# Optimization experiments

Hardware: AMD Instinct MI355X
Metric: run time of the kernel (lower is better)

## Reference

```python
"""Hybrid diffusion / flow-matching backbone: 4 interleaved layers over latent tokens with an un-noised context prefix.

Layer i uses token mixer (i mod 2): 0 -> chunked gMLP spatial gating unit, 1 -> bidirectional S5 diagonal SSM.
Every token mixer is followed by a dense SwiGLU FFN. Every sub-layer is pre-normalised with RMSNorm and modulated
adaLN-style (shift, scale, gate) from SiLU(c) for latent tokens and from SiLU(c_ctx) for context tokens, using the
same per-layer linear map. Context tokens pass through the same layer weights and read only context tokens; latent
S5 scans start from the final context scan state of their own direction.

Inputs:  x (BATCH, SEQ, D_MODEL), c (BATCH, D_MODEL), ctx (BATCH, CTX_LEN, D_MODEL), c_ctx (D_MODEL,), weights.
Output:  latent stream (BATCH, SEQ, D_MODEL) after the final RMSNorm.
"""
import math
import jax
import jax.numpy as jnp
from jax import lax

D_MODEL = 2048
BATCH = 2
SEQ = 8192
DEPTH = 4

GRID_W = 64
CTX_LEN = 256
N_MIXERS = 2
CHUNK = 128
GM_WIDTH = 2 * D_MODEL
GM_HEADS = 16
GM_HEAD_DIM = GM_WIDTH // GM_HEADS
S5_WIDTH = D_MODEL
S5_GROUP = 16
S5_GROUPS = S5_WIDTH // S5_GROUP
S5_STATE = 64
FFN_HIDDEN = -(-8 * D_MODEL // (3 * 256)) * 256
N_GM_LAYERS = (DEPTH + 1) // 2
N_S5_LAYERS = DEPTH // 2
EPS = 1e-6


def rmsnorm(x, g):
    xf = x.astype(jnp.float32)
    y = xf * lax.rsqrt(jnp.mean(xf * xf, axis=-1, keepdims=True) + EPS)
    return (y * g.astype(jnp.float32)).astype(x.dtype)


def layernorm(x, g, b):
    xf = x.astype(jnp.float32)
    mu = jnp.mean(xf, axis=-1, keepdims=True)
    xc = xf - mu
    var = jnp.mean(xc * xc, axis=-1, keepdims=True)
    y = xc * lax.rsqrt(var + EPS) * g.astype(jnp.float32) + b.astype(jnp.float32)
    return y.astype(x.dtype)


def adaln(cond, w, b):
    m = jax.nn.silu(cond) @ w + b
    return jnp.split(m, 6, axis=-1)


def modulate(h, shift, scale):
    return h * (1 + scale) + shift


def sincos_2d(L):
    """Fixed 2D sin-cos absolute embedding of the latent grid, (L, D_MODEL)."""
    rows = L // GRID_W
    r, col = jnp.meshgrid(jnp.arange(rows, dtype=jnp.float32),
                          jnp.arange(GRID_W, dtype=jnp.float32), indexing='ij')
    r = r.reshape(-1)
    col = col.reshape(-1)
    q = D_MODEL // 4
    omega = 1.0 / (10000.0 ** (jnp.arange(q, dtype=jnp.float32) / q))

    def emb(p):
        ang = p[:, None] * omega[None, :]
        return jnp.concatenate([jnp.sin(ang), jnp.cos(ang)], axis=-1)

    return jnp.concatenate([emb(r), emb(col)], axis=-1)


def swiglu(h, w1, w3, w2):
    return (jax.nn.silu(h @ w1) * (h @ w3)) @ w2


def gmlp_mixer(h, w_in, ln_g, ln_b, w_s, b_s, w_out):
    """Chunked spatial gating unit: u * (W_s v + b), W_s per head group over CHUNK positions (bidirectional)."""
    bsz, L, _ = h.shape
    z = jax.nn.gelu(h @ w_in)
    u, v = jnp.split(z, 2, axis=-1)
    v = layernorm(v, ln_g, ln_b)
    n_chunks = L // CHUNK
    vc = v.reshape(bsz, n_chunks, CHUNK, GM_HEADS, GM_HEAD_DIM)
    s = jnp.einsum('hij,bcjhd->bcihd', w_s, vc) + b_s.T[None, None, :, :, None]
    return (u * s.reshape(bsz, L, GM_WIDTH)) @ w_out


def s5_discretize(a_re, a_im, log_dt, b_re, b_im):
    """Zero-order hold: A_bar = exp(dt A), B_bar = (A_bar - 1) / A * B. Per-group step size."""
    A = lax.complex(a_re.astype(jnp.float32), a_im.astype(jnp.float32))
    dt = jnp.exp(log_dt.astype(jnp.float32))[:, None]
    dtA = A * dt
    a_bar = jnp.exp(dtA)
    Bm = lax.complex(b_re.astype(jnp.float32), b_im.astype(jnp.float32))
    b_bar = ((a_bar - 1) / A)[..., None] * Bm
    return (dtA, a_bar, b_bar)


def _linrec_combine(e1, e2):
    a1, b1 = e1
    a2, b2 = e2
    return a1 * a2, a2 * b1 + b2


def s5_scan(u, h0, dtA, a_bar, b_bar, c_re, c_im, emit):
    """One-direction S5 scan. u (B, L, G, Q) float32, h0 (B, G, P) complex64.
    Associative scan over positions within CHUNK-sized blocks, state carried between blocks.
    Returns (Re(C h) of shape (B, L, G, Q) or None, final state (B, G, P))."""
    bsz, L = u.shape[0], u.shape[1]
    n_chunks = L // CHUNK
    uc = jnp.moveaxis(u.reshape(bsz, n_chunks, CHUNK, S5_GROUPS, S5_GROUP), 1, 0)
    decay = jnp.exp(jnp.arange(1, CHUNK + 1, dtype=jnp.float32)[:, None, None] * dtA)
    br, bi = jnp.real(b_bar), jnp.imag(b_bar)
    cr, ci = c_re.astype(jnp.float32), c_im.astype(jnp.float32)

    def body(h, uk):
        bu = lax.complex(jnp.einsum('gpq,btgq->btgp', br, uk),
                         jnp.einsum('gpq,btgq->btgp', bi, uk))
        a = jnp.broadcast_to(a_bar, bu.shape)
        _, hs = lax.associative_scan(_linrec_combine, (a, bu), axis=1)
        hs = hs + decay * h[:, None]
        y = (jnp.einsum('gqp,btgp->btgq', cr, jnp.real(hs))
             - jnp.einsum('gqp,btgp->btgq', ci, jnp.imag(hs))) if emit else None
        return hs[:, -1], y

    h_final, ys = lax.scan(body, h0, uc)
    y = jnp.moveaxis(ys, 0, 1).reshape(bsz, L, S5_GROUPS, S5_GROUP) if emit else None
    return y, h_final


def s5_readout(y_fwd, y_bwd, u, d, w_glu, dtype):
    """Sum of directions + D*u, then GELU and full GLU output projection."""
    y = y_fwd + y_bwd + u * d.astype(jnp.float32).reshape(S5_GROUPS, S5_GROUP)
    z = jax.nn.gelu(y.reshape(y.shape[0], y.shape[1], S5_WIDTH)).astype(dtype)
    a, g = jnp.split(z @ w_glu, 2, axis=-1)
    return a * jax.nn.sigmoid(g)


def s5_mixer(hl, hc, w_in, a_re, a_im, log_dt, b_re, b_im, c_re, c_im, d, w_glu, ctx_out):
    """Bidirectional S5 over context (alone) and latent (initialised from context final states).
    hl (B, L, D), hc (B, CTX_LEN, D). Per-direction params indexed [0]=forward, [1]=backward."""
    dirs = [s5_discretize(a_re[k], a_im[k], log_dt[k], b_re[k], b_im[k]) + (c_re[k], c_im[k])
            for k in range(2)]

    def proj(h):
        return (h @ w_in).astype(jnp.float32).reshape(h.shape[0], h.shape[1], S5_GROUPS, S5_GROUP)

    uc = proj(hc)
    ul = proj(hl)
    h0 = jnp.zeros((hc.shape[0], S5_GROUPS, S5_STATE), jnp.complex64)
    y_cf, h_cf = s5_scan(uc, h0, *dirs[0], ctx_out)
    y_cb, h_cb = s5_scan(uc[:, ::-1], h0, *dirs[1], ctx_out)
    y_lf, _ = s5_scan(ul, h_cf, *dirs[0], True)
    y_lb, _ = s5_scan(ul[:, ::-1], h_cb, *dirs[1], True)
    out_l = s5_readout(y_lf, y_lb[:, ::-1], ul, d, w_glu, hl.dtype)
    out_c = s5_readout(y_cf, y_cb[:, ::-1], uc, d, w_glu, hc.dtype) if ctx_out else None
    return out_l, out_c


def setup_inputs(seed: int = 0) -> dict:
    key = jax.random.key(seed)
    ks = jax.random.split(key, 32)
    f32 = jnp.float32
    D, F, EA, EB = D_MODEL, FFN_HIDDEN, GM_WIDTH, S5_WIDTH
    G, P, Q = S5_GROUPS, S5_STATE, S5_GROUP
    nrm = lambda k, shape, s: jax.random.normal(k, shape, f32) * s
    a_im = jnp.broadcast_to(math.pi * jnp.arange(P, dtype=f32), (N_S5_LAYERS, 2, G, P))
    return {
        "x": nrm(ks[0], (BATCH, SEQ, D), 1.0),
        "c": nrm(ks[1], (BATCH, D), 1.0),
        "ctx": nrm(ks[2], (BATCH, CTX_LEN, D), 1.0),
        "c_ctx": nrm(ks[3], (D,), 1.0),
        "ada_w": nrm(ks[4], (DEPTH, D, 6 * D), 0.5 * D ** -0.5),
        "ada_b": nrm(ks[5], (DEPTH, 6 * D), 0.01),
        "norm1_g": 1.0 + nrm(ks[6], (DEPTH, D), 0.02),
        "norm2_g": 1.0 + nrm(ks[7], (DEPTH, D), 0.02),
        "ffn_w1": nrm(ks[8], (DEPTH, D, F), D ** -0.5),
        "ffn_w3": nrm(ks[9], (DEPTH, D, F), D ** -0.5),
        "ffn_w2": nrm(ks[10], (DEPTH, F, D), F ** -0.5),
        "gm_w_in": nrm(ks[11], (N_GM_LAYERS, D, 2 * EA), D ** -0.5),
        "gm_ln_g": 1.0 + nrm(ks[12], (N_GM_LAYERS, EA), 0.02),
        "gm_ln_b": nrm(ks[13], (N_GM_LAYERS, EA), 0.02),
        "gm_w_s": nrm(ks[14], (N_GM_LAYERS, GM_HEADS, CHUNK, CHUNK), CHUNK ** -0.5),
        "gm_b_s": 1.0 + nrm(ks[15], (N_GM_LAYERS, GM_HEADS, CHUNK), 0.1),
        "gm_w_out": nrm(ks[16], (N_GM_LAYERS, EA, D), EA ** -0.5),
        "s5_w_in": nrm(ks[17], (N_S5_LAYERS, D, EB), D ** -0.5),
        "s5_a_re": -0.5 * jnp.exp(nrm(ks[18], (N_S5_LAYERS, 2, G, P), 0.05)),
        "s5_a_im": a_im,
        "s5_log_dt": jax.random.uniform(ks[19], (N_S5_LAYERS, 2, G), f32,
                                        math.log(1e-3), math.log(1e-1)),
        "s5_b_re": nrm(ks[20], (N_S5_LAYERS, 2, G, P, Q), (2 * Q) ** -0.5),
        "s5_b_im": nrm(ks[21], (N_S5_LAYERS, 2, G, P, Q), (2 * Q) ** -0.5),
        "s5_c_re": nrm(ks[22], (N_S5_LAYERS, 2, G, Q, P), P ** -0.5),
        "s5_c_im": nrm(ks[23], (N_S5_LAYERS, 2, G, Q, P), P ** -0.5),
        "s5_d": nrm(ks[24], (N_S5_LAYERS, EB), 1.0),
        "s5_w_glu": nrm(ks[25], (N_S5_LAYERS, EB, 2 * D), EB ** -0.5),
        "final_g": 1.0 + nrm(ks[26], (D,), 0.02),
    }


def reference(x, c, ctx, c_ctx, ada_w, ada_b, norm1_g, norm2_g, ffn_w1, ffn_w3, ffn_w2,
              gm_w_in, gm_ln_g, gm_ln_b, gm_w_s, gm_b_s, gm_w_out,
              s5_w_in, s5_a_re, s5_a_im, s5_log_dt, s5_b_re, s5_b_im, s5_c_re, s5_c_im, s5_d, s5_w_glu,
              final_g):
    L = x.shape[1]
    h = x + sincos_2d(L).astype(x.dtype)[None]
    hc = ctx
    s5_layers = [i for i in range(DEPTH) if i % N_MIXERS == 1]
    last_s5 = s5_layers[-1] if s5_layers else -1
    cond_l = c[:, None, :]
    cond_c = c_ctx[None, None, :]
    for i in range(DEPTH):
        ctx_read = i <= last_s5
        ctx_carry = i < last_s5
        j = i // N_MIXERS
        sh1, sc1, g1, sh2, sc2, g2 = adaln(cond_l, ada_w[i], ada_b[i])
        hin = modulate(rmsnorm(h, norm1_g[i]), sh1, sc1)
        if ctx_read:
            csh1, csc1, cg1, csh2, csc2, cg2 = adaln(cond_c, ada_w[i], ada_b[i])
            cin = modulate(rmsnorm(hc, norm1_g[i]), csh1, csc1)
        if i % N_MIXERS == 0:
            gm = (gm_w_in[j], gm_ln_g[j], gm_ln_b[j], gm_w_s[j], gm_b_s[j], gm_w_out[j])
            h = h + g1 * gmlp_mixer(hin, *gm)
            if ctx_carry:
                hc = hc + cg1 * gmlp_mixer(cin, *gm)
        else:
            out_l, out_c = s5_mixer(hin, cin, s5_w_in[j], s5_a_re[j], s5_a_im[j], s5_log_dt[j],
                                    s5_b_re[j], s5_b_im[j], s5_c_re[j], s5_c_im[j], s5_d[j],
                                    s5_w_glu[j], ctx_carry)
            h = h + g1 * out_l
            if ctx_carry:
                hc = hc + cg1 * out_c
        h = h + g2 * swiglu(modulate(rmsnorm(h, norm2_g[i]), sh2, sc2), ffn_w1[i], ffn_w3[i], ffn_w2[i])
        if ctx_carry:
            hc = hc + cg2 * swiglu(modulate(rmsnorm(hc, norm2_g[i]), csh2, csc2),
                                   ffn_w1[i], ffn_w3[i], ffn_w2[i])
    return rmsnorm(h, final_g)
```

## Files before the change

### kernel.hip

```cpp
#include <hip/hip_runtime.h>
#include <cstdio>
#include <cstdint>
namespace pg8 {
#define PG8_LAS __attribute__((address_space(3)))
typedef unsigned short bf16_t;
typedef short bf16x8 __attribute__((ext_vector_type(8)));
typedef float f32x4 __attribute__((ext_vector_type(4)));
typedef unsigned u32x4 __attribute__((ext_vector_type(4)));
constexpr int BM = 256, BK = 64, HALF = 128, HTB = HALF * BK * 2  , STAGE_BYTES = 8 * HTB, NXCD = 8, WGM = 8;

__host__ __device__ __forceinline__ int lds_byte(int r, int c) { const int st = (r >> 4) * 2 + (c >> 5), rr = r & 15, cc = c & 31, ob = rr * 64 + cc * 2; return st * 1024 + (ob ^ (((ob >> 9) & 1) << 5)); }
__host__ __device__ __forceinline__ void stage_rc(int b, int& R, int& C) { const int st = b / 1024, sb = b % 1024, swz = sb ^ (((sb >> 9) & 1) << 5); R = (st >> 1) * 16 + swz / 64; C = (st & 1) * 32 + (swz % 64) / 2; }
__host__ __device__ __forceinline__ int perm32(int rho) { const int n = rho >> 4, i = rho & 15; return 8 * (i >> 2) + 4 * n + (i & 3); }

struct Unit { int pm, pn; };
struct Gemm { const bf16_t* A; const bf16_t* Bt; int M, N, K; int lda; };

struct StaticOrder {
    int nM, nN, nwg, G, c;
    __host__ __device__ void init(int M, int N, int G_, int c_) { nM = M / BM; nN = N / BM; nwg = nM * nN; G = G_; c = c_; }
    __host__ __device__ bool next(int i, Unit& u) const {
        const long L = (long)i * G + c; if (L >= nwg) return false;
        int wgid = (int)L; { const int q = nwg / NXCD, r = nwg % NXCD, xcd = wgid % NXCD, off = wgid / NXCD; wgid = (xcd < r ? xcd * (q + 1) : r * (q + 1) + (xcd - r) * q) + off; }
        const int nig = WGM * nN, gid = wgid / nig, fm = gid * WGM, gsz = (nM - fm) < WGM ? (nM - fm) : WGM;
        u.pm = fm + ((wgid % nig) % gsz); u.pn = (wgid % nig) / gsz; return true;
    }
    __device__ __forceinline__ void a_ready(const Unit&) const {}
    __device__ __forceinline__ void done(const Unit&) const {}
};

__device__ __forceinline__ unsigned cvt_pk_bf16(float lo, float hi) { unsigned r; asm volatile("v_cvt_pk_bf16_f32 %0, %1, %2" : "=v"(r) : "v"(lo), "v"(hi)); return r; }
typedef float f32x2 __attribute__((ext_vector_type(2)));
__device__ __forceinline__ f32x2 gelu_pk(f32x2 v) {
    const f32x2 av = __builtin_elementwise_abs(v), d = av * 0.2316418882f + 1.0f;
    f32x2 t; t.x = __builtin_amdgcn_rcpf(d.x); t.y = __builtin_amdgcn_rcpf(d.y);
    f32x2 q = t * 0.5307027145f + (-0.7265760135f); q = q * t + 0.7107068705f; q = q * t + (-0.142248368f); q = q * t + 0.127414796f; q = q * t;
    const f32x2 s = (v * v) * (-0.72134752044f);
    f32x2 e; e.x = __builtin_amdgcn_exp2f(s.x); e.y = __builtin_amdgcn_exp2f(s.y);
    const f32x2 m = v * (q * e), r = v - m;
    f32x2 o; o.x = v.x < 0.f ? m.x : r.x; o.y = v.y < 0.f ? m.y : r.y; return o;
}


__device__ __forceinline__ float sigmoid_f(float x) { return __builtin_amdgcn_rcpf(1.0f + __builtin_amdgcn_exp2f(-1.44269504f * x)); }
__device__ __forceinline__ float silu_f(float x) { return x * sigmoid_f(x); }
__device__ __forceinline__ float gelu_tanh_f(float x) { const float u = x * (1.0f + 0.044715f * x * x); return x * __builtin_amdgcn_rcpf(1.0f + __builtin_amdgcn_exp2f(-2.30220820f * u)); }
__device__ __forceinline__ int row_set(int pm) { return pm < 32 ? 0 : (pm < 64 ? 1 : 2); }

struct EpiPlainBf16 {
    static constexpr bool PERM = true, AFTER_DRAIN = false;
    bf16_t* O; int ldc;
    __device__ __forceinline__ void operator()(const f32x4 (&acc)[2][2][4][2], const Unit& u, int wr, int wc, int fr, int fq) const {
        const int row0 = u.pm * BM + wr * 64 + fr, col0 = u.pn * BM + wc * 32 + 8 * fq;
#pragma unroll
        for (int ai = 0; ai < 2; ++ai)
#pragma unroll
            for (int m = 0; m < 4; ++m) { bf16_t* rowp = O + (size_t)(row0 + ai * HALF + m * 16) * ldc + col0;
#pragma unroll
                for (int bj = 0; bj < 2; ++bj) { const f32x4 v0 = acc[ai][bj][m][0], v1 = acc[ai][bj][m][1];
                    u32x4 w; w.x = cvt_pk_bf16(v0[0], v0[1]); w.y = cvt_pk_bf16(v0[2], v0[3]); w.z = cvt_pk_bf16(v1[0], v1[1]); w.w = cvt_pk_bf16(v1[2], v1[3]);
                    *(u32x4*)(rowp + bj * HALF) = w; } }
    }
};
struct EpiG1 {
    static constexpr bool PERM = true, AFTER_DRAIN = false;
    bf16_t* U; bf16_t* V; float* vstat;
    __device__ __forceinline__ void operator()(const f32x4 (&acc)[2][2][4][2], const Unit& u, int wr, int wc, int fr, int fq) const {
        const bool isv = u.pn >= 16;
        const int row0 = u.pm * BM + wr * 64 + fr, col0 = (u.pn & 15) * BM + wc * 32 + 8 * fq;
        bf16_t* base = isv ? V : U;
#pragma unroll
        for (int ai = 0; ai < 2; ++ai)
#pragma unroll
            for (int m = 0; m < 4; ++m) { const int row = row0 + ai * HALF + m * 16; bf16_t* rowp = base + (size_t)row * 4096 + col0; float s = 0.f, ss = 0.f;
#pragma unroll
                for (int bj = 0; bj < 2; ++bj) { f32x4 v0 = acc[ai][bj][m][0], v1 = acc[ai][bj][m][1];
#pragma unroll
                    for (int e = 0; e < 4; ++e) { v0[e] = gelu_tanh_f(v0[e]); v1[e] = gelu_tanh_f(v1[e]); s += v0[e] + v1[e]; ss += v0[e] * v0[e] + v1[e] * v1[e]; }
                    u32x4 w; w.x = cvt_pk_bf16(v0[0], v0[1]); w.y = cvt_pk_bf16(v0[2], v0[3]); w.z = cvt_pk_bf16(v1[0], v1[1]); w.w = cvt_pk_bf16(v1[2], v1[3]);
                    *(u32x4*)(rowp + bj * HALF) = w; }
                if (isv) { s += __shfl_xor(s, 16); s += __shfl_xor(s, 32); ss += __shfl_xor(ss, 16); ss += __shfl_xor(ss, 32);
                    if (fq == 0) { f32x2 o; o.x = s; o.y = ss; *(f32x2*)(vstat + ((size_t)row * 64 + (u.pn - 16) * 4 + wc) * 2) = o; } } }
    }
};
struct EpiResid {
    static constexpr bool PERM = false, AFTER_DRAIN = false;
    float* H; const float* gate;
    __device__ __forceinline__ void operator()(const f32x4 (&acc)[2][2][4][2], const Unit& u, int wr, int wc, int fr, int fq) const {
        const int row0 = u.pm * BM + wr * 64 + fr, col0 = u.pn * BM + wc * 32 + 4 * fq;
        const float* g = gate + row_set(u.pm) * (6 * 2048) + col0;
        f32x4 gv[2][2];
#pragma unroll
        for (int bj = 0; bj < 2; ++bj)
#pragma unroll
            for (int n = 0; n < 2; ++n) gv[bj][n] = *(const f32x4*)(g + bj * HALF + n * 16);
#pragma unroll
        for (int ai = 0; ai < 2; ++ai)
#pragma unroll
            for (int m = 0; m < 4; ++m) { float* rowp = H + (size_t)(row0 + ai * HALF + m * 16) * 2048 + col0;
#pragma unroll
                for (int bj = 0; bj < 2; ++bj)
#pragma unroll
                    for (int n = 0; n < 2; ++n) { f32x4* p = (f32x4*)(rowp + bj * HALF + n * 16); *p = *p + gv[bj][n] * acc[ai][bj][m][n]; } }
    }
};
struct EpiSwiGLU {
    static constexpr bool PERM = true, AFTER_DRAIN = false;
    bf16_t* O;
    __device__ __forceinline__ void operator()(const f32x4 (&acc)[2][2][4][2], const Unit& u, int wr, int wc, int fr, int fq) const {
        const int row0 = u.pm * BM + wr * 64 + fr, col0 = u.pn * HALF + wc * 32 + 8 * fq;
#pragma unroll
        for (int ai = 0; ai < 2; ++ai)
#pragma unroll
            for (int m = 0; m < 4; ++m) { bf16_t* rowp = O + (size_t)(row0 + ai * HALF + m * 16) * 5632 + col0;
                f32x4 a0 = acc[ai][0][m][0], a1 = acc[ai][0][m][1]; const f32x4 b0 = acc[ai][1][m][0], b1 = acc[ai][1][m][1];
#pragma unroll
                for (int e = 0; e < 4; ++e) { a0[e] = silu_f(a0[e]) * b0[e]; a1[e] = silu_f(a1[e]) * b1[e]; }
                u32x4 w; w.x = cvt_pk_bf16(a0[0], a0[1]); w.y = cvt_pk_bf16(a0[2], a0[3]); w.z = cvt_pk_bf16(a1[0], a1[1]); w.w = cvt_pk_bf16(a1[2], a1[3]);
                *(u32x4*)rowp = w; }
    }
};
struct EpiGluResid {
    static constexpr bool PERM = false, AFTER_DRAIN = false;
    float* H; const float* gate;
    __device__ __forceinline__ void operator()(const f32x4 (&acc)[2][2][4][2], const Unit& u, int wr, int wc, int fr, int fq) const {
        const int row0 = u.pm * BM + wr * 64 + fr, col0 = u.pn * HALF + wc * 32 + 4 * fq;
        const float* g = gate + row_set(u.pm) * (6 * 2048) + col0;
        f32x4 gv[2];
#pragma unroll
        for (int n = 0; n < 2; ++n) gv[n] = *(const f32x4*)(g + n * 16);
#pragma unroll
        for (int ai = 0; ai < 2; ++ai)
#pragma unroll
            for (int m = 0; m < 4; ++m) { float* rowp = H + (size_t)(row0 + ai * HALF + m * 16) * 2048 + col0;
#pragma unroll
                for (int n = 0; n < 2; ++n) { const f32x4 a = acc[ai][0][m][n], gg = acc[ai][1][m][n]; f32x4 o;
#pragma unroll
                    for (int e = 0; e < 4; ++e) o[e] = a[e] * sigmoid_f(gg[e]);
                    f32x4* p = (f32x4*)(rowp + n * 16); *p = *p + gv[n] * o; } }
    }
};

struct GroupOrder {
    int G, c;
    __host__ __device__ void init(int G_, int c_) { G = G_; c = c_; }
    __host__ __device__ bool next(int i, Unit& u) const { const int L = i * G + c; if (L >= 512) return false; u.pm = L; u.pn = L >> 2; return true; }
    __device__ __forceinline__ void a_ready(const Unit&) const {}
    __device__ __forceinline__ void done(const Unit&) const {}
};
struct EpiS5In {
    static constexpr bool PERM = true, AFTER_DRAIN = false;
    bf16_t* XL; bf16_t* XC;
    __device__ __forceinline__ void operator()(const f32x4 (&acc)[2][2][4][2], const Unit& u, int wr, int wc, int fr, int fq) const {
        const int row0 = u.pm * BM + wr * 64 + fr;
#pragma unroll
        for (int ai = 0; ai < 2; ++ai)
#pragma unroll
            for (int m = 0; m < 4; ++m) { const int row = row0 + ai * HALF + m * 16;
#pragma unroll
                for (int bj = 0; bj < 2; ++bj) { const int col0 = u.pn * BM + bj * HALF + wc * 32 + 8 * fq, g = col0 >> 4, q0 = col0 & 15;
                    bf16_t* dst = row < 16384 ? XL + ((size_t)(g * 1024 + (row >> 4)) * 512 + 16 * (row & 15) + q0)
                                              : XC + ((size_t)(g * 32 + ((row - 16384) >> 4)) * 512 + 16 * (row & 15) + q0);
                    const f32x4 v0 = acc[ai][bj][m][0], v1 = acc[ai][bj][m][1];
                    u32x4 w; w.x = cvt_pk_bf16(v0[0], v0[1]); w.y = cvt_pk_bf16(v0[2], v0[3]); w.z = cvt_pk_bf16(v1[0], v1[1]); w.w = cvt_pk_bf16(v1[2], v1[3]);
                    *(u32x4*)dst = w; } }
    }
};
struct EpiS5State {
    static constexpr bool PERM = true, AFTER_DRAIN = false;
    bf16_t* SL;
    __device__ __forceinline__ void operator()(const f32x4 (&acc)[2][2][4][2], const Unit& u, int wr, int wc, int fr, int fq) const {
        const int row0 = u.pm * BM + wr * 64 + fr, col0 = wc * 32 + 8 * fq;
#pragma unroll
        for (int ai = 0; ai < 2; ++ai)
#pragma unroll
            for (int m = 0; m < 4; ++m) { bf16_t* rowp = SL + (size_t)(row0 + ai * HALF + m * 16) * 256 + col0;
#pragma unroll
                for (int bj = 0; bj < 2; ++bj) { const f32x4 v0 = acc[ai][bj][m][0], v1 = acc[ai][bj][m][1];
                    u32x4 w; w.x = cvt_pk_bf16(v0[0], v0[1]); w.y = cvt_pk_bf16(v0[2], v0[3]); w.z = cvt_pk_bf16(v1[0], v1[1]); w.w = cvt_pk_bf16(v1[2], v1[3]);
                    *(u32x4*)(rowp + bj * HALF) = w; } }
    }
};
struct EpiS5Out {
    static constexpr bool PERM = true, AFTER_DRAIN = false;
    bf16_t* Z;
    __device__ __forceinline__ void operator()(const f32x4 (&acc)[2][2][4][2], const Unit& u, int wr, int wc, int fr, int fq) const {
        const int c0 = (u.pm & 3) * BM + wr * 64 + fr, g = u.pn;
#pragma unroll
        for (int ai = 0; ai < 2; ++ai)
#pragma unroll
            for (int m = 0; m < 4; ++m) { const int c = c0 + ai * HALF + m * 16;
#pragma unroll
                for (int bj = 0; bj < 2; ++bj) { const int n0 = bj * HALF + wc * 32 + 8 * fq, t = n0 >> 4, q0 = n0 & 15;
                    f32x4 v0 = acc[ai][bj][m][0], v1 = acc[ai][bj][m][1];
#pragma unroll
                    for (int e = 0; e < 4; ++e) { v0[e] = gelu_tanh_f(v0[e]); v1[e] = gelu_tanh_f(v1[e]); }
                    u32x4 w; w.x = cvt_pk_bf16(v0[0], v0[1]); w.y = cvt_pk_bf16(v0[2], v0[3]); w.z = cvt_pk_bf16(v1[0], v1[1]); w.w = cvt_pk_bf16(v1[2], v1[3]);
                    *(u32x4*)(Z + (size_t)(16 * c + t) * 2048 + 16 * g + q0) = w; } }
    }
};

template <class Epi, class Sched, bool ALIGN_EPI = false, bool SP2 = false>
__device__ __forceinline__ void gemm_phase(PG8_LAS unsigned char* lds, const Gemm g, const Sched& S, const Epi& E) {
    int tid_ = threadIdx.x; asm volatile("" : "+v"(tid_));
    const int tid = tid_, wid = __builtin_amdgcn_readfirstlane(tid >> 6), lane = tid & 63, wr = wid >> 2, wc = wid & 3, fr = lane & 15, fq = lane >> 4;
    const int K = g.K, nt = K / BK, lda = g.lda ? g.lda : K;
    unsigned voffA[2], voffB[2];
#pragma unroll
    for (int i = 0; i < 2; ++i) { int R, C; stage_rc(tid * 16 + i * 8192, R, C); const int Rb = Epi::PERM ? ((R & ~31) + perm32(R & 31)) : R;
        voffA[i] = (unsigned)(R * lda + C) * 2u; voffB[i] = (unsigned)(Rb * K + C) * 2u; }
    const size_t kstep = (size_t)(BK * 2);
    const size_t hstepB = (size_t)HALF * K * 2, hstepA = (size_t)HALF * lda * 2;
    const size_t tstepB = 2 * hstepB, tstepA = 2 * hstepA;
    const unsigned ldsw = (unsigned)wid * 1024u;
    const int aoff = lds_byte(wr * 64 + fr, fq * 8), boff = lds_byte(wc * 32 + fr, fq * 8);
#define PG8_SA(b, h) (((b) * 2 + (h)) * HTB)
#define PG8_SB(b, h) ((4 + (b) * 2 + (h)) * HTB)
#define PG8_STAGE(bufoff, gbase, voff) do { _Pragma("unroll") for (int _i = 0; _i < 2; ++_i) \
        __builtin_amdgcn_global_load_lds((const unsigned*)((const char*)(gbase) + (voff)[_i]), (PG8_LAS unsigned*)(lds + (bufoff) + ldsw + _i * 8192), 16, 0, 0); } while (0)
#define PG8_LDA(dst, b, h) do { _Pragma("unroll") for (int m = 0; m < 4; ++m) _Pragma("unroll") for (int k = 0; k < 2; ++k) dst[m][k] = *(const PG8_LAS bf16x8*)(lds + PG8_SA(b, h) + aoff + m * 2048 + k * 1024); } while (0)
#define PG8_LDB(dst, b, h) do { _Pragma("unroll") for (int n = 0; n < 2; ++n) _Pragma("unroll") for (int k = 0; k < 2; ++k) dst[n][k] = *(const PG8_LAS bf16x8*)(lds + PG8_SB(b, h) + boff + n * 2048 + k * 1024); } while (0)
#define PG8_MMA(ai, bj, At, Bt) do { __builtin_amdgcn_s_setprio(1); _Pragma("unroll") for (int m = 0; m < 4; ++m) _Pragma("unroll") for (int n = 0; n < 2; ++n) _Pragma("unroll") for (int k = 0; k < 2; ++k) \
        acc[ai][bj][m][n] = __builtin_amdgcn_mfma_f32_16x16x32_bf16(Bt[n][k], At[m][k], acc[ai][bj][m][n], 0, 0, 0); __builtin_amdgcn_s_setprio(0); } while (0)
#define PG8_WAIT_V(n) asm volatile("s_waitcnt vmcnt(" #n ")" ::: "memory")
#define PG8_WAIT_L(n) asm volatile("s_waitcnt lgkmcnt(" #n ")" ::: "memory")
#define PG8_BAR __builtin_amdgcn_s_barrier()
#define PG8_SCHED __builtin_amdgcn_sched_barrier(0)
    Unit cur, nxt; int ui = 0;
    if (!S.next(0, cur)) return;
    f32x4 acc[2][2][4][2];
#pragma unroll
    for (int a = 0; a < 2; ++a)
#pragma unroll
        for (int b = 0; b < 2; ++b)
#pragma unroll
            for (int m = 0; m < 4; ++m)
#pragma unroll
                for (int n = 0; n < 2; ++n) acc[a][b][m][n] = (f32x4){0.f, 0.f, 0.f, 0.f};
    bf16x8 At[4][2], B0[2][2], B1[2][2];
    const char* cA = (const char*)g.A + (size_t)cur.pm * tstepA; const char* cB = (const char*)g.Bt + (size_t)cur.pn * tstepB;
    S.a_ready(cur);
    if constexpr (SP2) {
        PG8_STAGE(PG8_SB(0, 0), cB, voffB); PG8_STAGE(PG8_SB(0, 1), cB + hstepB, voffB); PG8_STAGE(PG8_SA(0, 0), cA, voffA); PG8_STAGE(PG8_SA(0, 1), cA + hstepA, voffA);
        if (wr == 1) PG8_BAR;
        PG8_WAIT_V(2); PG8_BAR;
        PG8_STAGE(PG8_SB(1, 0), cB + kstep, voffB); PG8_STAGE(PG8_SA(1, 0), cA + kstep, voffA); PG8_STAGE(PG8_SB(1, 1), cB + hstepB + kstep, voffB);
        PG8_WAIT_V(6); PG8_BAR;
    } else {
        PG8_STAGE(PG8_SB(0, 0), cB, voffB); PG8_STAGE(PG8_SA(0, 0), cA, voffA); PG8_STAGE(PG8_SB(0, 1), cB + hstepB, voffB); PG8_STAGE(PG8_SA(0, 1), cA + hstepA, voffA);
        if (wr == 1) PG8_BAR;
        PG8_WAIT_V(4); PG8_BAR;
        PG8_STAGE(PG8_SB(1, 0), cB + kstep, voffB); PG8_STAGE(PG8_SA(1, 0), cA + kstep, voffA); PG8_STAGE(PG8_SB(1, 1), cB + hstepB + kstep, voffB);
        PG8_WAIT_V(6); PG8_BAR;
    }
    for (;;) {
        const bool has_next = S.next(ui + 1, nxt);
        const char* nA = has_next ? (const char*)g.A + (size_t)nxt.pm * tstepA : cA; const char* nB = has_next ? (const char*)g.Bt + (size_t)nxt.pn * tstepB : cB;
#pragma unroll 1
        for (int t = 0; t < nt; t += 2) {
            const bool last = (t == nt - 2);
            const char* a1 = cA + (size_t)(t + 1) * kstep;
            const char* a2 = last ? nA : cA + (size_t)(t + 2) * kstep; const char* b2 = last ? nB : cB + (size_t)(t + 2) * kstep;
            const char* a3 = a2 + kstep; const char* b3 = b2 + kstep;
            if (last && has_next) S.a_ready(nxt);
            if constexpr (SP2) {
            PG8_LDB(B0, 0, 0); PG8_LDB(B1, 0, 1); PG8_SCHED; PG8_LDA(At, 0, 0); PG8_STAGE(PG8_SA(1, 1), a1 + hstepA, voffA);
            PG8_WAIT_V(8); PG8_WAIT_L(0); PG8_BAR; PG8_MMA(0, 0, At, B0); PG8_MMA(0, 1, At, B1); PG8_BAR; PG8_SCHED;
            PG8_LDA(At, 0, 1); PG8_STAGE(PG8_SB(0, 0), b2, voffB); PG8_STAGE(PG8_SB(0, 1), b2 + hstepB, voffB); PG8_STAGE(PG8_SA(0, 0), a2, voffA);
            PG8_WAIT_V(8); PG8_WAIT_L(0); PG8_BAR; PG8_MMA(1, 0, At, B0); PG8_MMA(1, 1, At, B1); PG8_BAR; PG8_SCHED;
            PG8_LDB(B0, 1, 0); PG8_LDB(B1, 1, 1); PG8_SCHED; PG8_LDA(At, 1, 0); PG8_STAGE(PG8_SA(0, 1), a2 + hstepA, voffA);
            PG8_WAIT_V(8); PG8_WAIT_L(0); PG8_BAR; PG8_MMA(0, 0, At, B0); PG8_MMA(0, 1, At, B1); PG8_BAR; PG8_SCHED;
            PG8_LDA(At, 1, 1); PG8_STAGE(PG8_SB(1, 0), b3, voffB); PG8_STAGE(PG8_SB(1, 1), b3 + hstepB, voffB); PG8_STAGE(PG8_SA(1, 0), a3, voffA);
            PG8_WAIT_V(8); PG8_WAIT_L(0); PG8_BAR; PG8_MMA(1, 0, At, B0); PG8_MMA(1, 1, At, B1); PG8_BAR; PG8_SCHED;
            } else {
            PG8_LDB(B0, 0, 0); PG8_SCHED; PG8_LDA(At, 0, 0); PG8_STAGE(PG8_SA(1, 1), a1 + hstepA, voffA);
            PG8_WAIT_L(8); PG8_BAR; PG8_WAIT_L(0); PG8_MMA(0, 0, At, B0); PG8_BAR; PG8_SCHED;
            PG8_LDB(B1, 0, 1); PG8_STAGE(PG8_SB(0, 0), b2, voffB);
            PG8_BAR; PG8_WAIT_L(0); PG8_MMA(0, 1, At, B1); PG8_BAR;
            PG8_LDA(At, 0, 1); PG8_STAGE(PG8_SA(0, 0), a2, voffA);
            PG8_BAR; PG8_WAIT_L(0); PG8_MMA(1, 0, At, B0); PG8_BAR; PG8_SCHED;
            PG8_STAGE(PG8_SB(0, 1), b2 + hstepB, voffB);
            PG8_WAIT_V(6); PG8_BAR; PG8_MMA(1, 1, At, B1); PG8_BAR;
            PG8_LDB(B0, 1, 0); PG8_SCHED; PG8_LDA(At, 1, 0); PG8_STAGE(PG8_SA(0, 1), a2 + hstepA, voffA);
            PG8_WAIT_L(8); PG8_BAR; PG8_WAIT_L(0); PG8_MMA(0, 0, At, B0); PG8_BAR; PG8_SCHED;
            PG8_LDB(B1, 1, 1); PG8_STAGE(PG8_SB(1, 0), b3, voffB);
            PG8_BAR; PG8_WAIT_L(0); PG8_MMA(0, 1, At, B1); PG8_BAR;
            PG8_LDA(At, 1, 1); PG8_STAGE(PG8_SA(1, 0), a3, voffA);
            PG8_BAR; PG8_WAIT_L(0); PG8_MMA(1, 0, At, B0); PG8_BAR; PG8_SCHED;
            PG8_STAGE(PG8_SB(1, 1), b3 + hstepB, voffB);
            PG8_WAIT_V(6); PG8_BAR; PG8_MMA(1, 1, At, B1); PG8_BAR;
            }
        }
        if constexpr (ALIGN_EPI) { if (wr == 0) PG8_BAR; }
        if constexpr (!Epi::AFTER_DRAIN) { E(acc, cur, wr, wc, fr, fq); S.done(cur); }
        if (!has_next) break;
#pragma unroll
        for (int a = 0; a < 2; ++a)
#pragma unroll
            for (int b = 0; b < 2; ++b)
#pragma unroll
                for (int m = 0; m < 4; ++m)
#pragma unroll
                    for (int n = 0; n < 2; ++n) acc[a][b][m][n] = (f32x4){0.f, 0.f, 0.f, 0.f};
        cur = nxt; cA = nA; cB = nB; ++ui;
        if constexpr (ALIGN_EPI) { if (wr == 1) PG8_BAR; }
    }
    PG8_WAIT_V(0);
    if constexpr (!ALIGN_EPI) { if (wr == 0) PG8_BAR; }
    PG8_BAR;
    if constexpr (Epi::AFTER_DRAIN) { E.fused(acc, cur, wr, wc, fr, fq, lds, wid, lane); S.done(cur); }
#undef PG8_SA
#undef PG8_SB
#undef PG8_STAGE
#undef PG8_LDA
#undef PG8_LDB
#undef PG8_MMA
#undef PG8_WAIT_V
#undef PG8_WAIT_L
#undef PG8_BAR
#undef PG8_SCHED
}
}

constexpr int NWAVES = 8, NTHR = NWAVES * 64;
constexpr int D = 2048, BATCH = 2, SEQ = 8192, ML = BATCH * SEQ, CTXL = 256, MC = BATCH * CTXL, M = ML + MC;
constexpr int FF = 5632, EA = 4096, NH = 16, HDIM = 256, CHUNK = 128, NCHUNK = M / CHUNK;
constexpr int SG = 128, SP = 64, SQ = 16;
constexpr int DEPTH = 4;
constexpr float EPS = 1e-6f;
static_assert(M % 256 == 0 && NCHUNK == 132, "row tiling");

constexpr size_t MiB = 1u << 20;
constexpr size_t WS_CTL = 0, CTL_ZERO_BYTES = 1 * MiB;
constexpr size_t WS_MOD = 1 * MiB;
constexpr size_t WS_S5A = 2 * MiB;
constexpr size_t WS_S5B = 3 * MiB;
constexpr size_t WS_WSB = 11 * MiB;
constexpr size_t WS_VSTAT = 12 * MiB;
constexpr size_t WS_WGIN = 32 * MiB;
constexpr size_t WS_WGOUT = 96 * MiB;
constexpr size_t WS_WF13 = 128 * MiB;
constexpr size_t WS_WF2 = 304 * MiB;
constexpr size_t WS_WSIN = 392 * MiB;
constexpr size_t WS_WGLU = 408 * MiB;
constexpr size_t WS_H = 440 * MiB;
constexpr size_t WS_XN = 572 * MiB;
constexpr size_t WS_BIG = 640 * MiB;
constexpr size_t WS_ZU = WS_BIG, WS_ZV = WS_BIG + 132 * MiB;
constexpr size_t WS_HID = WS_BIG;
constexpr size_t WS_SU = WS_BIG, WS_SZ = WS_BIG + 66 * MiB;
constexpr size_t WS_YF = WS_BIG + 132 * MiB, WS_YB = WS_BIG + 264 * MiB;
constexpr size_t WS_XL = WS_BIG, WS_XC = WS_BIG + 128 * MiB;
constexpr size_t WS_SL = WS_BIG + 132 * MiB, WS_SC = WS_BIG + 196 * MiB;
constexpr size_t WS_SZ2 = WS_BIG + 200 * MiB;
constexpr size_t WS_MOUTT = WS_BIG + 396 * MiB;
constexpr size_t WS_M2T = WS_MOUTT + 64 * MiB;
constexpr size_t WS_A16 = WS_M2T + 32 * MiB;
constexpr size_t WS_END = WS_A16 + 1 * MiB;
#ifndef S5_NAIVE
#define S5_NAIVE 0
#endif
constexpr size_t WS_Z = S5_NAIVE ? WS_SZ : WS_SZ2;
constexpr int CW_BAR = 4096;

constexpr int RING_OFF = 0, RING_BYTES = 131072;
constexpr int LDSCTL_OFF = RING_BYTES, MISC_OFF = LDSCTL_OFF + 320;
constexpr int LDS_BYTES = 147456;
static_assert(MISC_OFF + 128 <= LDS_BYTES, "LDS map");

#define GAS __attribute__((address_space(1)))
#define LAS __attribute__((address_space(3)))
typedef unsigned short bf16;
typedef unsigned v4u __attribute__((ext_vector_type(4)));
typedef unsigned v2u __attribute__((ext_vector_type(2)));
typedef float f32x4 __attribute__((ext_vector_type(4)));
typedef float f32x2 __attribute__((ext_vector_type(2)));
typedef float f32x16 __attribute__((ext_vector_type(16)));
typedef short bf16x8 __attribute__((ext_vector_type(8)));
typedef GAS unsigned gu32;
#define RLX_AGENT __ATOMIC_RELAXED, __HIP_MEMORY_SCOPE_AGENT
#define LDS_WAIT() asm volatile("s_waitcnt lgkmcnt(0)" ::: "memory")
__device__ __forceinline__ unsigned f2bf(float f) { unsigned u = __builtin_bit_cast(unsigned, f); return (u + 0x7fffu + ((u >> 16) & 1u)) >> 16; }
__device__ __forceinline__ unsigned pk2(float lo, float hi) { return f2bf(lo) | (f2bf(hi) << 16); }
__device__ __forceinline__ float bf2f(unsigned short b) { return __builtin_bit_cast(float, (unsigned)b << 16); }
__device__ __forceinline__ float wave_sum(float v) {
#pragma unroll
    for (int o = 1; o < 64; o <<= 1) v += __shfl_xor(v, o);
    return v;
}

#define XB_TMO      128
#define XB_XCNT(j)  (256  + 64 * (j))
#define XB_XSUB(j)  (1280 + 64 * (j))
#define XB_XGEN(j)  (2304 + 64 * (j))
#define XB_TOP      3328
#define XB_TOPGEN   3392
#define XCD_BAR_WORDS 3456
#define XB_SPIN_CAP (1u << 18)

__device__ __forceinline__ unsigned xb_ld(unsigned* p)              { return __hip_atomic_load(p, __ATOMIC_RELAXED, __HIP_MEMORY_SCOPE_AGENT); }
__device__ __forceinline__ unsigned xb_add(unsigned* p, unsigned v) { return __hip_atomic_fetch_add(p, v, __ATOMIC_RELAXED, __HIP_MEMORY_SCOPE_AGENT); }
__device__ __forceinline__ unsigned xb_xcc_id() { return (unsigned)__builtin_amdgcn_s_getreg((3 << 11) | 20) & 0xFu; }
#define XB_SPIN(cond, bar) do { unsigned _sp = 0; while (cond) { __builtin_amdgcn_s_sleep(1); \
    if ((++_sp & 255u) == 0u) { if (xb_ld(&(bar)[XB_TMO])) break; if (_sp > XB_SPIN_CAP) { atomicAdd(&(bar)[XB_TMO], 1u); break; } } } } while (0)

struct XcdBarrier {
    unsigned* bar; unsigned x;
    volatile LAS unsigned* st;
};

__device__ __forceinline__ XcdBarrier xcd_barrier_post(unsigned* bar, volatile LAS unsigned* st) {
    XcdBarrier b; b.bar = bar; b.x = xb_xcc_id(); b.st = st;
    if (threadIdx.x == 0) (void)xb_add(&bar[XB_XCNT(b.x)], 1u);
    return b;
}
__device__ __forceinline__ void xcd_barrier_complete(unsigned* bar, unsigned x, unsigned& nloc, unsigned& nx) {
    const unsigned G = gridDim.x * gridDim.y * gridDim.z;
    unsigned sum, cnt, mine, sp = 0u;
    for (;;) {
        sum = 0u; cnt = 0u; mine = 0u;
#pragma unroll
        for (unsigned j = 0; j < 16; ++j) { const unsigned c = xb_ld(&bar[XB_XCNT(j)]); sum += c; cnt += (c > 0u) ? 1u : 0u; mine = (j == x) ? c : mine; }
        if (sum == G) break;
        __builtin_amdgcn_s_sleep(1);
        if ((++sp & 255u) == 0u) { if (xb_ld(&bar[XB_TMO])) break; if (sp > XB_SPIN_CAP) { atomicAdd(&bar[XB_TMO], 1u); break; } }
    }
    nloc = mine > 0u ? mine : 1u; nx = cnt > 0u ? cnt : 1u;
}

__device__ __forceinline__ void xcd_barrier(const XcdBarrier& b) {
    asm volatile("s_waitcnt vmcnt(0)" ::: "memory");
    __syncthreads();
    if (threadIdx.x == 0) {
        unsigned* bar = b.bar;
        __builtin_amdgcn_s_waitcnt(0);
        unsigned nloc = b.st[0], nx = b.st[1];
        if (nloc == 0u) { xcd_barrier_complete(bar, b.x, nloc, nx); b.st[0] = nloc; b.st[1] = nx; }
        const unsigned old = xb_add(&bar[XB_XSUB(b.x)], 1u);
        const unsigned gen = old / nloc;
        if (old + 1u == (gen + 1u) * nloc) {
            __builtin_amdgcn_fence(__ATOMIC_RELEASE, "agent");
            asm volatile("s_waitcnt vmcnt(0)" ::: "memory");
            const unsigned og = xb_add(&bar[XB_TOP], 1u);
            const unsigned tg = og / nx;
            if (og + 1u == (tg + 1u) * nx) xb_add(&bar[XB_TOPGEN], 1u);
            else XB_SPIN(xb_ld(&bar[XB_TOPGEN]) == tg, bar);
            __builtin_amdgcn_fence(__ATOMIC_ACQUIRE, "agent");
            xb_add(&bar[XB_XGEN(b.x)], 1u);
            asm volatile("s_waitcnt vmcnt(0)" ::: "memory");
        } else {
            XB_SPIN(xb_ld(&bar[XB_XGEN(b.x)]) == gen, bar);
            __builtin_amdgcn_fence(__ATOMIC_ACQUIRE, "agent");
            asm volatile("s_waitcnt vmcnt(0)" ::: "memory");
        }
    }
    __syncthreads();
}

struct Args { const float* in[28]; float* out; unsigned char* ws; int ph_lo, ph_hi; };
enum InIdx { I_X = 0, I_C, I_CTX, I_CCTX, I_ADAW, I_ADAB, I_N1G, I_N2G, I_W1, I_W3, I_W2, I_GWIN, I_GLNG, I_GLNB, I_GWS, I_GBS, I_GWOUT,
             I_SWIN, I_SARE, I_SAIM, I_SLDT, I_SBRE, I_SBIM, I_SCRE, I_SCIM, I_SD, I_SWGLU, I_FING };

__device__ __forceinline__ int opaque_tid() { int t = threadIdx.x; asm volatile("" : "+v"(t)); return t; }
#define PHASE_IDS const int tid = opaque_tid(), lane = tid & 63, wave = __builtin_amdgcn_readfirstlane(tid >> 6); (void)tid; (void)lane; (void)wave

__device__ __forceinline__ void adaln_items(const Args& a, LAS unsigned char* lds, int wg, int nwg) {
    PHASE_IDS;
    LAS float* cs = (LAS float*)lds;
    LAS float* red = cs + 3 * 2048;
    const float* c = a.in[I_C]; const float* cc = a.in[I_CCTX];
    for (int i = tid; i < 3 * 2048; i += NTHR) { const int s = i >> 11, k = i & 2047; const float v = s < 2 ? c[s * 2048 + k] : cc[k]; cs[i] = v / (1.0f + expf(-v)); }
    __syncthreads();
    float* MOD = (float*)(a.ws + WS_MOD);
    const int cq = tid & 15, kg = tid >> 4;
    for (int item = wg; item < DEPTH * 192; item += nwg) {
        const int layer = item / 192, n0 = (item % 192) * 64;
        const float* W = a.in[I_ADAW] + (size_t)layer * 2048 * 12288 + n0 + 4 * cq;
        f32x4 a0 = {0.f, 0.f, 0.f, 0.f}, a1 = a0, a2 = a0;
#pragma unroll 8
        for (int k = kg; k < 2048; k += 32) { const f32x4 w = *(const GAS f32x4*)(W + (size_t)k * 12288); a0 += cs[k] * w; a1 += cs[2048 + k] * w; a2 += cs[4096 + k] * w; }
#pragma unroll
        for (int e = 0; e < 4; ++e) { red[(kg * 3 + 0) * 64 + 4 * cq + e] = a0[e]; red[(kg * 3 + 1) * 64 + 4 * cq + e] = a1[e]; red[(kg * 3 + 2) * 64 + 4 * cq + e] = a2[e]; }
        __syncthreads();
        if (tid < 192) { const int s = tid >> 6, col = tid & 63; float t = 0.f;
            for (int g = 0; g < 32; ++g) t += red[(g * 3 + s) * 64 + col];
            MOD[(size_t)(layer * 3 + s) * 12288 + n0 + col] = t + a.in[I_ADAB][layer * 12288 + n0 + col]; }
        __syncthreads();
    }
}
__device__ __forceinline__ void tr_item(const float* W, int ld, int K, int ncols, bf16* WT, int mode, LAS float* scr, int item, int lane) {
    const int nblk = ncols / 32, kb = item / nblk, nb = item % nblk, k0 = 64 * kb, n0 = 32 * nb;
    const int drow0 = mode == 0 ? n0 : (256 * (n0 >> 7) + (n0 & 127) + (mode == 2 ? 128 : 0));
#pragma unroll 8
    for (int i = 0; i < 32; ++i) { const int kk = 2 * i + (lane >> 5); scr[kk * 33 + (lane & 31)] = W[(size_t)(k0 + kk) * ld + n0 + (lane & 31)]; }
    LDS_WAIT(); asm volatile("" ::: "memory");
    const int c = lane & 7;
#pragma unroll
    for (int j = 0; j < 4; ++j) { const int n = (lane >> 3) + 8 * j; const LAS float* s = scr + (8 * c) * 33 + n;
        v4u o; o.x = pk2(s[0 * 33], s[1 * 33]); o.y = pk2(s[2 * 33], s[3 * 33]); o.z = pk2(s[4 * 33], s[5 * 33]); o.w = pk2(s[6 * 33], s[7 * 33]);
        *(GAS v4u*)(WT + (size_t)(drow0 + n) * K + k0 + 8 * c) = o; }
    LDS_WAIT(); asm volatile("" ::: "memory");
}
constexpr int TR_GIN = 2 * 8192, TR_GOUT = 2 * 4096, TR_FFN = 4 * 3 * 5632, TR_SIN = 2 * 2048, TR_GLU = 2 * 2 * 2048, TR_TOTAL = TR_GIN + TR_GOUT + TR_FFN + TR_SIN + TR_GLU;
__device__ __forceinline__ void transpose_items(const Args& a, LAS unsigned char* lds, int vcu, int G) {
    PHASE_IDS; const int gw = vcu * NWAVES + wave, ngw = G * NWAVES;
    LAS float* scr = (LAS float*)(lds + wave * 16384);
    unsigned char* ws = a.ws;
    for (int it0 = gw; it0 < TR_TOTAL; it0 += ngw) {
        int it = it0;
        if (it < TR_GIN) { const int j = it / 8192, r = it % 8192; tr_item(a.in[I_GWIN] + (size_t)j * 2048 * 8192, 8192, 2048, 8192, (bf16*)(ws + WS_WGIN) + (size_t)j * 8192 * 2048, 0, scr, r, lane); continue; } it -= TR_GIN;
        if (it < TR_GOUT) { const int j = it / 4096, r = it % 4096; tr_item(a.in[I_GWOUT] + (size_t)j * 4096 * 2048, 2048, 4096, 2048, (bf16*)(ws + WS_WGOUT) + (size_t)j * 2048 * 4096, 0, scr, r, lane); continue; } it -= TR_GOUT;
        if (it < TR_FFN) { const int i = it / 16896, r = it % 16896, which = r / 5632, rr = r % 5632;
            if (which == 0) tr_item(a.in[I_W1] + (size_t)i * 2048 * 5632, 5632, 2048, 5632, (bf16*)(ws + WS_WF13) + (size_t)i * 11264 * 2048, 1, scr, rr, lane);
            else if (which == 1) tr_item(a.in[I_W3] + (size_t)i * 2048 * 5632, 5632, 2048, 5632, (bf16*)(ws + WS_WF13) + (size_t)i * 11264 * 2048, 2, scr, rr, lane);
            else tr_item(a.in[I_W2] + (size_t)i * 5632 * 2048, 2048, 5632, 2048, (bf16*)(ws + WS_WF2) + (size_t)i * 2048 * 5632, 0, scr, rr, lane);
            continue; } it -= TR_FFN;
        if (it < TR_SIN) { const int j = it / 2048, r = it % 2048; tr_item(a.in[I_SWIN] + (size_t)j * 2048 * 2048, 2048, 2048, 2048, (bf16*)(ws + WS_WSIN) + (size_t)j * 2048 * 2048, 0, scr, r, lane); continue; } it -= TR_SIN;
        { const int j = it / 4096, r = it % 4096, half = r / 2048, rr = r % 2048;
          tr_item(a.in[I_SWGLU] + (size_t)j * 2048 * 4096 + half * 2048, 4096, 2048, 2048, (bf16*)(ws + WS_WGLU) + (size_t)j * 4096 * 2048, 1 + half, scr, rr, lane); }
    }
}
__device__ __forceinline__ void small_prologue(const Args& a, int vcu, int G) {
    PHASE_IDS; const int gtid = vcu * NTHR + tid, ngt = G * NTHR;
    bf16* WSB = (bf16*)(a.ws + WS_WSB);
    for (int i = gtid; i < 2 * 16 * 128 * 128; i += ngt) WSB[i] = (bf16)f2bf(a.in[I_GWS][i]);
    f32x2* S5A = (f32x2*)(a.ws + WS_S5A); f32x2* S5B = (f32x2*)(a.ws + WS_S5B);
    for (int i = gtid; i < 2 * 2 * SG * SP; i += ngt) {
        const int lg = i / SP;
        const float dt = expf(a.in[I_SLDT][lg]), are = a.in[I_SARE][i], aim = a.in[I_SAIM][i];
        const float e = expf(dt * are), th = dt * aim, abr = e * cosf(th), abi = e * sinf(th);
        f32x2 ab; ab.x = abr; ab.y = abi; S5A[i] = ab;
        const float nr = abr - 1.0f, ni = abi, den = 1.0f / (are * are + aim * aim);
        const float cr = (nr * are + ni * aim) * den, ci = (ni * are - nr * aim) * den;
        for (int q = 0; q < SQ; ++q) { const float br = a.in[I_SBRE][(size_t)i * SQ + q], bi = a.in[I_SBIM][(size_t)i * SQ + q];
            f32x2 o; o.x = cr * br - ci * bi; o.y = cr * bi + ci * br; S5B[(size_t)i * SQ + q] = o; }
    }
}

template <bool INIT> __device__ __forceinline__ void norm_phase(const Args& a, const float* gain, const float* modl  , int which, int vcu, int G) {
    PHASE_IDS; const int gw = vcu * NWAVES + wave, ngw = G * NWAVES;
    float* H = (float*)(a.ws + WS_H); bf16* XN = (bf16*)(a.ws + WS_XN);
    for (int row = gw; row < M; row += ngw) {
        const int set = row < ML ? (row >> 13) : 2;
        GAS f32x4* hr = (GAS f32x4*)(H + (size_t)row * D) + lane;
        f32x4 v[8];
        if (INIT) {
            if (row < ML) {
                const GAS f32x4* xr = (const GAS f32x4*)(a.in[I_X] + (size_t)row * D) + lane;
#pragma unroll
                for (int j = 0; j < 8; ++j) v[j] = xr[64 * j];
                const int t = row & (SEQ - 1); const float pr = (float)(t >> 6), pc = (float)(t & 63);
#pragma unroll
                for (int jj = 0; jj < 2; ++jj)
#pragma unroll
                    for (int e = 0; e < 4; ++e) { const float om = exp2f(-(float)(256 * jj + 4 * lane + e) * (13.287712379549449f / 512.0f));
                        const float ar = pr * om, ac = pc * om;
                        v[0 + jj][e] += sinf(ar); v[2 + jj][e] += cosf(ar); v[4 + jj][e] += sinf(ac); v[6 + jj][e] += cosf(ac); }
            } else {
                const GAS f32x4* xr = (const GAS f32x4*)(a.in[I_CTX] + (size_t)(row - ML) * D) + lane;
#pragma unroll
                for (int j = 0; j < 8; ++j) v[j] = xr[64 * j];
            }
#pragma unroll
            for (int j = 0; j < 8; ++j) hr[64 * j] = v[j];
        } else {
#pragma unroll
            for (int j = 0; j < 8; ++j) v[j] = hr[64 * j];
        }
        float ss = 0.f;
#pragma unroll
        for (int j = 0; j < 8; ++j) ss += (v[j].x * v[j].x + v[j].y * v[j].y) + (v[j].z * v[j].z + v[j].w * v[j].w);
        const float rinv = 1.0f / sqrtf(wave_sum(ss) * (1.0f / D) + EPS);
        const GAS f32x4* gp = (const GAS f32x4*)gain + lane;
        const GAS f32x4* shp = (const GAS f32x4*)(modl + (size_t)set * 12288 + (which * 3 + 0) * D) + lane;
        const GAS f32x4* scp = (const GAS f32x4*)(modl + (size_t)set * 12288 + (which * 3 + 1) * D) + lane;
        GAS v2u* o8 = (GAS v2u*)(XN + (size_t)row * D) + lane;
#pragma unroll
        for (int j = 0; j < 8; ++j) { const f32x4 g = gp[64 * j], sh = shp[64 * j], sc = scp[64 * j];
            const f32x4 y = v[j] * rinv * g * (1.0f + sc) + sh;
            v2u o; o.x = pk2(y.x, y.y); o.y = pk2(y.z, y.w); o8[64 * j] = o; }
    }
}
__device__ __forceinline__ void final_phase(const Args& a, int vcu, int G) {
    PHASE_IDS; const int gw = vcu * NWAVES + wave, ngw = G * NWAVES;
    const float* H = (const float*)(a.ws + WS_H);
    for (int row = gw; row < ML; row += ngw) {
        const GAS f32x4* hr = (const GAS f32x4*)(H + (size_t)row * D) + lane;
        f32x4 v[8]; float ss = 0.f;
#pragma unroll
        for (int j = 0; j < 8; ++j) { v[j] = hr[64 * j]; ss += (v[j].x * v[j].x + v[j].y * v[j].y) + (v[j].z * v[j].z + v[j].w * v[j].w); }
        const float rinv = 1.0f / sqrtf(wave_sum(ss) * (1.0f / D) + EPS);
        const GAS f32x4* gp = (const GAS f32x4*)a.in[I_FING] + lane;
        GAS f32x4* o = (GAS f32x4*)(a.out + (size_t)row * D) + lane;
#pragma unroll
        for (int j = 0; j < 8; ++j) o[64 * j] = v[j] * rinv * gp[64 * j];
    }
}

__device__ __forceinline__ void sgu_phase(const Args& a, int gl  , LAS unsigned char* lds, int wg, int nwg) {
    PHASE_IDS;
    bf16* ZU = (bf16*)(a.ws + WS_ZU); const bf16* ZV = (const bf16*)(a.ws + WS_ZV); const float* VSTAT = (const float*)(a.ws + WS_VSTAT);
    const bf16* WSB = (const bf16*)(a.ws + WS_WSB) + (size_t)gl * 16 * 128 * 128;
    const float* bs = a.in[I_GBS] + gl * 16 * 128; const float* lng = a.in[I_GLNG] + gl * EA; const float* lnb = a.in[I_GLNB] + gl * EA;
    LAS f32x2* st = (LAS f32x2*)lds;
    const int n = lane & 31, h = lane >> 5;
    for (int unit = wg; unit < NCHUNK * NH; unit += nwg) {
        const int c = unit / NH, hd = unit % NH, r0 = c * CHUNK;
        { const int j = tid >> 2, part = tid & 3; const GAS f32x4* p = (const GAS f32x4*)(VSTAT + ((size_t)(r0 + j) * 64 + part * 16) * 2);
          float s = 0.f, ss = 0.f;
#pragma unroll
          for (int q = 0; q < 8; ++q) { const f32x4 w = p[q]; s += w.x + w.z; ss += w.y + w.w; }
          s += __shfl_xor(s, 1); s += __shfl_xor(s, 2); ss += __shfl_xor(ss, 1); ss += __shfl_xor(ss, 2);
          if (part == 0) { const float mean = s * (1.0f / EA), var = ss * (1.0f / EA) - mean * mean; f32x2 o; o.x = mean; o.y = 1.0f / sqrtf(var + EPS); st[j] = o; } }
        __syncthreads();
        const int gcol = hd * HDIM + 32 * wave + n;
        const float lg = lng[gcol], lb = lnb[gcol];
        const GAS bf16* vp = (const GAS bf16*)ZV + (size_t)r0 * EA + gcol;
        unsigned short raw[8][8];
#pragma unroll
        for (int ks = 0; ks < 8; ++ks)
#pragma unroll
            for (int e = 0; e < 8; ++e) raw[ks][e] = vp[(size_t)(16 * ks + 8 * h + e) * EA];
        bf16x8 Bf[8];
#pragma unroll
        for (int ks = 0; ks < 8; ++ks) { float f[8];
#pragma unroll
            for (int e = 0; e < 8; ++e) { const f32x2 m = st[16 * ks + 8 * h + e]; f[e] = (bf2f(raw[ks][e]) - m.x) * m.y * lg + lb; }
            v4u w; w.x = pk2(f[0], f[1]); w.y = pk2(f[2], f[3]); w.z = pk2(f[4], f[5]); w.w = pk2(f[6], f[7]); Bf[ks] = __builtin_bit_cast(bf16x8, w); }
#pragma unroll 1
        for (int ib = 0; ib < 4; ++ib) {
            f32x16 acc;
#pragma unroll
            for (int r = 0; r < 16; ++r) acc[r] = 0.f;
            const GAS bf16x8* ap = (const GAS bf16x8*)(WSB + ((size_t)hd * 128 + 32 * ib + n) * 128 + 8 * h);
#pragma unroll
            for (int ks = 0; ks < 8; ++ks) { const bf16x8 Af = ap[2 * ks]; acc = __builtin_amdgcn_mfma_f32_32x32x16_bf16(Af, Bf[ks], acc, 0, 0, 0); }
#pragma unroll
            for (int r = 0; r < 16; ++r) { const int i = 32 * ib + (r & 3) + 8 * (r >> 2) + 4 * h; const float s = acc[r] + bs[hd * 128 + i];
                GAS bf16* up = (GAS bf16*)ZU + (size_t)(r0 + i) * EA + gcol; *up = (bf16)f2bf(bf2f(*up) * s); }
        }
        __syncthreads();
    }
}

__device__ __forceinline__ void s5_naive_phase(const Args& a, int sl  , int wg, int nwg) {
    PHASE_IDS;
    if (wave >= 2) return;
    const bf16* U = (const bf16*)(a.ws + WS_SU);
    for (int item = wg * 2 + wave; item < 2 * 2 * SG; item += nwg * 2) {
        const int b = item & 1, k = (item >> 1) & 1, g = item >> 2;
        const int pg = ((sl * 2 + k) * SG + g);
        const f32x2 ab = ((const f32x2*)(a.ws + WS_S5A))[(size_t)pg * SP + lane];
        float bre[16], bim[16], cr[16], ci[16];
#pragma unroll
        for (int q = 0; q < 16; ++q) { const f32x2 bb = ((const f32x2*)(a.ws + WS_S5B))[((size_t)pg * SP + lane) * SQ + q]; bre[q] = bb.x; bim[q] = bb.y;
            cr[q] = a.in[I_SCRE][((size_t)pg * SQ + q) * SP + lane]; ci[q] = a.in[I_SCIM][((size_t)pg * SQ + q) * SP + lane]; }
        float* Y = (float*)(a.ws + (k ? WS_YB : WS_YF));
        float hr = 0.f, hi = 0.f;
#pragma unroll 1
        for (int seg = 0; seg < 2; ++seg) {
            const int L = seg ? SEQ : CTXL, base = seg ? b * SEQ : ML + b * CTXL;
#pragma unroll 1
            for (int blk = 0; blk < L; blk += 64) {
                const int myt = k ? (L - 1 - (blk + lane)) : (blk + lane);
                const size_t row = (size_t)(base + myt);
                const GAS v4u* up = (const GAS v4u*)(U + row * D + 16 * g);
                const v4u u0 = up[0], u1 = up[1];
                float keep[16];
#pragma unroll
                for (int q = 0; q < 16; ++q) keep[q] = 0.f;
#pragma unroll 1
                for (int s = 0; s < 64; ++s) {
                    unsigned w[8];
                    w[0] = __builtin_amdgcn_readlane(u0.x, s); w[1] = __builtin_amdgcn_readlane(u0.y, s); w[2] = __builtin_amdgcn_readlane(u0.z, s); w[3] = __builtin_amdgcn_readlane(u0.w, s);
                    w[4] = __builtin_amdgcn_readlane(u1.x, s); w[5] = __builtin_amdgcn_readlane(u1.y, s); w[6] = __builtin_amdgcn_readlane(u1.z, s); w[7] = __builtin_amdgcn_readlane(u1.w, s);
                    float br = 0.f, bi = 0.f;
#pragma unroll
                    for (int q2 = 0; q2 < 8; ++q2) { const float ulo = __builtin_bit_cast(float, w[q2] << 16), uhi = __builtin_bit_cast(float, w[q2] & 0xffff0000u);
                        br += bre[2 * q2] * ulo + bre[2 * q2 + 1] * uhi; bi += bim[2 * q2] * ulo + bim[2 * q2 + 1] * uhi; }
                    const float nhr = ab.x * hr - ab.y * hi + br, nhi = ab.x * hi + ab.y * hr + bi; hr = nhr; hi = nhi;
#pragma unroll
                    for (int q = 0; q < 16; ++q) { const float y = wave_sum(cr[q] * hr - ci[q] * hi); keep[q] = (lane == s) ? y : keep[q]; }
                }
                GAS f32x4* yp = (GAS f32x4*)(Y + row * D + 16 * g);
#pragma unroll
                for (int q4 = 0; q4 < 4; ++q4) { f32x4 o; o.x = keep[4 * q4]; o.y = keep[4 * q4 + 1]; o.z = keep[4 * q4 + 2]; o.w = keep[4 * q4 + 3]; yp[q4] = o; }
            }
        }
    }
}
__device__ __forceinline__ void s5_combine_phase(const Args& a, int sl, int vcu, int G) {
    PHASE_IDS; const int gw = vcu * NWAVES + wave, ngw = G * NWAVES;
    const float* YF = (const float*)(a.ws + WS_YF); const float* YB = (const float*)(a.ws + WS_YB); const bf16* U = (const bf16*)(a.ws + WS_SU); bf16* Z = (bf16*)(a.ws + WS_SZ);
    const GAS f32x4* dp = (const GAS f32x4*)(a.in[I_SD] + sl * D) + lane;
    for (int row = gw; row < M; row += ngw) {
        const GAS f32x4* yf = (const GAS f32x4*)(YF + (size_t)row * D) + lane; const GAS f32x4* yb = (const GAS f32x4*)(YB + (size_t)row * D) + lane;
        const GAS v2u* up = (const GAS v2u*)(U + (size_t)row * D) + lane; GAS v2u* zp = (GAS v2u*)(Z + (size_t)row * D) + lane;
#pragma unroll
        for (int j = 0; j < 8; ++j) { const f32x4 f = yf[64 * j], bk = yb[64 * j], dd = dp[64 * j]; const v2u uu = up[64 * j];
            f32x4 u4; u4.x = __builtin_bit_cast(float, uu.x << 16); u4.y = __builtin_bit_cast(float, uu.x & 0xffff0000u); u4.z = __builtin_bit_cast(float, uu.y << 16); u4.w = __builtin_bit_cast(float, uu.y & 0xffff0000u);
            const f32x4 y = f + bk + u4 * dd;
            v2u o; o.x = pk2(pg8::gelu_tanh_f(y.x), pg8::gelu_tanh_f(y.y)); o.y = pk2(pg8::gelu_tanh_f(y.z), pg8::gelu_tanh_f(y.w)); zp[64 * j] = o; }
    }
}

__device__ __forceinline__ f32x2 cmul(f32x2 a, f32x2 b) { f32x2 r; r.x = a.x * b.x - a.y * b.y; r.y = a.x * b.y + a.y * b.x; return r; }
__device__ __forceinline__ void s5_precompute(const Args& a, LAS unsigned char* lds, int wg, int nwg) {
    PHASE_IDS;
    LAS f32x2* apw = (LAS f32x2*)lds;
    LAS f32x2* bbl = apw + 2 * 17 * 64;
    LAS f32x2* ccl = bbl + 2 * 64 * 16;
    LAS float* ktab = (LAS float*)(ccl + 2 * 16 * 64);
    for (int item = wg; item < 2 * SG; item += nwg) {
        const int sl = item >> 7, g = item & 127;
        if (tid < 128) { const int d = tid >> 6, p = tid & 63, pg = (sl * 2 + d) * SG + g, i = pg * SP + p;
            const float dt = expf(a.in[I_SLDT][pg]), are = a.in[I_SARE][i], aim = a.in[I_SAIM][i];
            for (int l = 0; l <= 16; ++l) { const float e = expf((float)l * (dt * are)), th = (float)l * (dt * aim); f32x2 o; o.x = e * cosf(th); o.y = e * sinf(th); apw[(d * 17 + l) * 64 + p] = o; }
            const f32x2 ab = apw[(d * 17 + 1) * 64 + p];
            const float nr = ab.x - 1.0f, ni = ab.y, den = 1.0f / (are * are + aim * aim);
            f32x2 coef; coef.x = (nr * are + ni * aim) * den; coef.y = (ni * are - nr * aim) * den;
            for (int q = 0; q < SQ; ++q) { f32x2 bq; bq.x = a.in[I_SBRE][(size_t)i * SQ + q]; bq.y = a.in[I_SBIM][(size_t)i * SQ + q]; bbl[(d * 64 + p) * 16 + q] = cmul(coef, bq); }
            ((f32x2*)(a.ws + WS_A16))[i] = apw[(d * 17 + 16) * 64 + p]; }
        for (int e = tid; e < 2 * 16 * 64; e += NTHR) { const int d = e >> 10, q = (e >> 6) & 15, p = e & 63; const size_t ci = ((size_t)((sl * 2 + d) * SG + g) * SQ + q) * SP + p;
            f32x2 o; o.x = a.in[I_SCRE][ci]; o.y = a.in[I_SCIM][ci]; ccl[e] = o; }
        __syncthreads();
        for (int o = tid; o < 8192; o += NTHR) { const int d = o >> 12, l = (o >> 8) & 15, q = (o >> 4) & 15, qp = o & 15; float acc = 0.f;
            for (int p = 0; p < 64; ++p) { const f32x2 ca = cmul(ccl[(d * 16 + q) * 64 + p], apw[(d * 17 + l) * 64 + p]), bb = bbl[(d * 64 + p) * 16 + qp]; acc += ca.x * bb.x - ca.y * bb.y; }
            ktab[o] = acc; }
        __syncthreads();
        bf16* MoutT = (bf16*)(a.ws + WS_MOUTT) + (size_t)(sl * SG + g) * 256 * 512;
        bf16* M2T = (bf16*)(a.ws + WS_M2T) + (size_t)(sl * SG + g) * 256 * 256;
        for (int ch = tid; ch < 256 * 64; ch += NTHR) { const int n = ch >> 6, jj = ch & 63, t = n >> 4, q = n & 15; float v[8];
            if (jj < 32) { const int s = jj >> 1, q0 = 8 * (jj & 1);
#pragma unroll
                for (int e = 0; e < 8; ++e) { const int qp = q0 + e;
                    v[e] = s < t ? ktab[((0 * 16 + (t - s)) * 16 + q) * 16 + qp] : (s > t ? ktab[((1 * 16 + (s - t)) * 16 + q) * 16 + qp]
                         : ktab[(0 * 16 * 16 + q) * 16 + qp] + ktab[((16) * 16 + q) * 16 + qp] + (q == qp ? a.in[I_SD][sl * D + 16 * g + q] : 0.f)); }
            } else { const int j2 = jj - 32, d = j2 >> 4, p0 = (j2 & 15) * 4, ex = d == 0 ? t + 1 : 16 - t;
#pragma unroll
                for (int pp = 0; pp < 4; ++pp) { const f32x2 ca = cmul(ccl[(d * 16 + q) * 64 + p0 + pp], apw[(d * 17 + ex) * 64 + p0 + pp]); v[2 * pp] = ca.x; v[2 * pp + 1] = -ca.y; } }
            v4u w; w.x = pk2(v[0], v[1]); w.y = pk2(v[2], v[3]); w.z = pk2(v[4], v[5]); w.w = pk2(v[6], v[7]);
            *(GAS v4u*)(MoutT + (size_t)n * 512 + 8 * jj) = w; }
        for (int ch = tid; ch < 256 * 32; ch += NTHR) { const int n = ch >> 5, jj = ch & 31, d = n >> 7, p = (n & 127) >> 1, im = n & 1, s = jj >> 1, q0 = 8 * (jj & 1), ex = d == 0 ? 15 - s : s; float v[8];
            const f32x2 ap = apw[(d * 17 + ex) * 64 + p];
#pragma unroll
            for (int e = 0; e < 8; ++e) { const f32x2 r = cmul(ap, bbl[(d * 64 + p) * 16 + q0 + e]); v[e] = im ? r.y : r.x; }
            v4u w; w.x = pk2(v[0], v[1]); w.y = pk2(v[2], v[3]); w.z = pk2(v[4], v[5]); w.w = pk2(v[6], v[7]);
            *(GAS v4u*)(M2T + (size_t)n * 256 + 8 * jj) = w; }
        __syncthreads();
    }
}
template <bool OUT> __device__ __forceinline__ void s5_ctx_gemm(const Args& a, int sl, int wg, int nwg) {
    PHASE_IDS;
    constexpr int K = OUT ? 512 : 256;
    const int r = lane & 31, hh = lane >> 5;
    for (int g = wg; g < SG; g += nwg) {
        const GAS bf16x8* ap = (const GAS bf16x8*)((const bf16*)(a.ws + WS_XC) + (size_t)(g * 32 + r) * 512 + 8 * hh);
        const bf16* Bt = OUT ? (const bf16*)(a.ws + WS_MOUTT) + (size_t)(sl * SG + g) * 256 * 512 : (const bf16*)(a.ws + WS_M2T) + (size_t)(sl * SG + g) * 256 * 256;
        const GAS bf16x8* bp = (const GAS bf16x8*)(Bt + (size_t)(32 * wave + r) * K + 8 * hh);
        f32x16 acc;
#pragma unroll
        for (int i = 0; i < 16; ++i) acc[i] = 0.f;
#pragma unroll 8
        for (int ks = 0; ks < K / 16; ++ks) acc = __builtin_amdgcn_mfma_f32_32x32x16_bf16(ap[2 * ks], bp[2 * ks], acc, 0, 0, 0);
        const int n = 32 * wave + r;
#pragma unroll
        for (int i = 0; i < 16; ++i) { const int c = (i & 3) + 8 * (i >> 2) + 4 * hh;
            if (OUT) { const int t = n >> 4, q = n & 15; ((GAS bf16*)(a.ws + WS_Z))[(size_t)(ML + 16 * c + t) * D + 16 * g + q] = (bf16)f2bf(pg8::gelu_tanh_f(acc[i])); }
            else ((GAS bf16*)(a.ws + WS_SC))[(size_t)(g * 32 + c) * 256 + n] = (bf16)f2bf(acc[i]); }
    }
}
__device__ __forceinline__ void s5_carry_phase(const Args& a, int sl, int wg, int nwg) {
    PHASE_IDS;
    if (wave >= 2) return;
    for (int item = wg * 2 + wave; item < 2 * 2 * SG; item += nwg * 2) {
        const int b = item & 1, d = (item >> 1) & 1, g = item >> 2;
        const f32x2 a16 = ((const f32x2*)(a.ws + WS_A16))[(size_t)((sl * 2 + d) * SG + g) * SP + lane];
        const GAS unsigned* SLw = (const GAS unsigned*)(a.ws + WS_SL) + (size_t)(g * 1024 + b * 512) * 128 + d * 64 + lane;
        const GAS unsigned* SCw = (const GAS unsigned*)(a.ws + WS_SC) + (size_t)(g * 32 + b * 16) * 128 + d * 64 + lane;
        GAS unsigned* XLw = (GAS unsigned*)(a.ws + WS_XL) + (size_t)(g * 1024 + b * 512) * 256 + 128 + d * 64 + lane;
        GAS unsigned* XCw = (GAS unsigned*)(a.ws + WS_XC) + (size_t)(g * 32 + b * 16) * 256 + 128 + d * 64 + lane;
        float hr = 0.f, hi = 0.f;
        unsigned b0[16], b1[16], b2[16];
#define S5_CIDX(bi, j) ((bi) == 0 ? (d ? 15 - (j) : (j)) : (d ? 511 - (((bi) - 1) * 16 + (j)) : ((bi) - 1) * 16 + (j)))
#define S5_LOAD(bi, arr) do { _Pragma("unroll") for (int j = 0; j < 16; ++j) { const int ci = S5_CIDX(bi, j); arr[j] = (bi) == 0 ? SCw[(size_t)ci * 128] : SLw[(size_t)ci * 128]; } } while (0)
#define S5_PROC(bi, arr) do { _Pragma("unroll") for (int j = 0; j < 16; ++j) { const int ci = S5_CIDX(bi, j); const unsigned hw = pk2(hr, hi); \
            if ((bi) == 0) XCw[(size_t)ci * 256] = hw; else XLw[(size_t)ci * 256] = hw; \
            const float sr = __builtin_bit_cast(float, arr[j] << 16), si = __builtin_bit_cast(float, arr[j] & 0xffff0000u); \
            const float nr = a16.x * hr - a16.y * hi + sr, ni = a16.x * hi + a16.y * hr + si; hr = nr; hi = ni; } } while (0)
        S5_LOAD(0, b0); S5_LOAD(1, b1); S5_LOAD(2, b2);
#pragma unroll 1
        for (int it = 0; it < 11; ++it) { const int bi = 3 * it;
            S5_PROC(bi, b0);     if (bi + 3 < 33) S5_LOAD(bi + 3, b0);
            S5_PROC(bi + 1, b1); if (bi + 4 < 33) S5_LOAD(bi + 4, b1);
            S5_PROC(bi + 2, b2); if (bi + 5 < 33) S5_LOAD(bi + 5, b2);
        }
#undef S5_CIDX
#undef S5_LOAD
#undef S5_PROC
    }
}

#ifndef MK_ONE_LAUNCH
#define MK_ONE_LAUNCH 1
#endif
constexpr int N_PHASES = 2 + 2 * 16;

__global__ void __launch_bounds__(NTHR, 2) fwd_kernel(Args args) {
    extern __shared__ __attribute__((aligned(16))) unsigned char lds_raw[];
    LAS unsigned char* lds = (LAS unsigned char*)lds_raw;
    const int tid = threadIdx.x;
    const int G = gridDim.x, bx = blockIdx.x;
    const int vcu = (G % 8 == 0) ? (bx % 8) * (G / 8) + bx / 8 : bx;
    unsigned char* ws = args.ws;
    volatile LAS unsigned* MISC = (volatile LAS unsigned*)(lds + MISC_OFF);
    for (int u = tid; u < (LDS_BYTES - LDSCTL_OFF) / 4; u += NTHR) ((LAS unsigned*)(lds + LDSCTL_OFF))[u] = 0u;
    __syncthreads();
    const int lo = args.ph_lo, hi = args.ph_hi;
    XcdBarrier bar; bar.bar = (unsigned*)(ws + WS_CTL) + CW_BAR; bar.x = 0; bar.st = nullptr;
    if (hi - lo > 1) bar = xcd_barrier_post((unsigned*)(ws + WS_CTL) + CW_BAR, MISC + 8);
#define RUN(k) (lo <= (k) && (k) < hi)
#define SEAM(k) do { if (RUN(k) && RUN((k) + 1)) xcd_barrier(bar); } while (0)
    float* H = (float*)(ws + WS_H); pg8::bf16_t* XN = (pg8::bf16_t*)(ws + WS_XN);
    const float* MOD = (const float*)(ws + WS_MOD);

#ifndef NO_PRO
    if (RUN(0)) {
        adaln_items(args, lds, vcu, G);
        transpose_items(args, lds, vcu, G);
        small_prologue(args, vcu, G);
#if !S5_NAIVE
        __syncthreads();
        s5_precompute(args, lds, vcu, G);
#endif
    }
#endif
    SEAM(0);
    if (RUN(1)) norm_phase<true>(args, args.in[I_N1G], MOD, 0, vcu, G);
    SEAM(1);

#ifdef UNROLL_LP
#pragma unroll
#else
#pragma unroll 1
#endif
    for (int lp = 0; lp < 2; ++lp) {
        const int pb = 2 + lp * 16;
        {
            const int layer = 2 * lp; const float* modl = MOD + (size_t)layer * 3 * 12288;
            if (RUN(pb + 0)) {
                pg8::Gemm g{XN, (const pg8::bf16_t*)(ws + WS_WGIN) + (size_t)lp * 8192 * 2048, M, 8192, D}; pg8::StaticOrder S; S.init(M, 8192, G, bx);
                pg8::EpiG1 E{(pg8::bf16_t*)(ws + WS_ZU), (pg8::bf16_t*)(ws + WS_ZV), (float*)(ws + WS_VSTAT)};
                pg8::gemm_phase<pg8::EpiG1, pg8::StaticOrder, true, true>(lds + RING_OFF, g, S, E);
            }
            SEAM(pb + 0);
            #ifndef NO_SGU
            if (RUN(pb + 1)) sgu_phase(args, lp, lds, bx, G);
#endif
            SEAM(pb + 1);
            if (RUN(pb + 2)) {
                pg8::Gemm g{(const pg8::bf16_t*)(ws + WS_ZU), (const pg8::bf16_t*)(ws + WS_WGOUT) + (size_t)lp * 2048 * 4096, M, D, EA}; pg8::StaticOrder S; S.init(M, D, G, bx);
                pg8::EpiResid E{H, modl + 2 * D};
                pg8::gemm_phase<pg8::EpiResid, pg8::StaticOrder, true, true>(lds + RING_OFF, g, S, E);
            }
            SEAM(pb + 2);
            if (RUN(pb + 3)) norm_phase<false>(args, args.in[I_N2G] + layer * D, modl, 1, vcu, G);
            SEAM(pb + 3);
            if (RUN(pb + 4)) {
                pg8::Gemm g{XN, (const pg8::bf16_t*)(ws + WS_WF13) + (size_t)layer * 11264 * 2048, M, 2 * FF, D}; pg8::StaticOrder S; S.init(M, 2 * FF, G, bx);
                pg8::EpiSwiGLU E{(pg8::bf16_t*)(ws + WS_HID)};
                pg8::gemm_phase<pg8::EpiSwiGLU, pg8::StaticOrder, true, true>(lds + RING_OFF, g, S, E);
            }
            SEAM(pb + 4);
            if (RUN(pb + 5)) {
                pg8::Gemm g{(const pg8::bf16_t*)(ws + WS_HID), (const pg8::bf16_t*)(ws + WS_WF2) + (size_t)layer * 2048 * 5632, M, D, FF}; pg8::StaticOrder S; S.init(M, D, G, bx);
                pg8::EpiResid E{H, modl + 5 * D};
                pg8::gemm_phase<pg8::EpiResid, pg8::StaticOrder, true, true>(lds + RING_OFF, g, S, E);
            }
            SEAM(pb + 5);
            if (RUN(pb + 6)) norm_phase<false>(args, args.in[I_N1G] + (layer + 1) * D, modl + 3 * 12288, 0, vcu, G);
            SEAM(pb + 6);
        }
        {
            const int layer = 2 * lp + 1; const float* modl = MOD + (size_t)layer * 3 * 12288; const int ps = pb + 7;
#if S5_NAIVE
            if (RUN(ps + 0)) {
                pg8::Gemm g{XN, (const pg8::bf16_t*)(ws + WS_WSIN) + (size_t)lp * 2048 * 2048, M, D, D}; pg8::StaticOrder S; S.init(M, D, G, bx);
                pg8::EpiPlainBf16 E{(pg8::bf16_t*)(ws + WS_SU), D};
                pg8::gemm_phase<pg8::EpiPlainBf16, pg8::StaticOrder, true, true>(lds + RING_OFF, g, S, E);
            }
            SEAM(ps + 0);
            if (RUN(ps + 1)) s5_naive_phase(args, lp, bx, G);
            SEAM(ps + 1);
            if (RUN(ps + 2)) s5_combine_phase(args, lp, vcu, G);
            SEAM(ps + 2);
            SEAM(ps + 3);
#else
            if (RUN(ps + 0)) {
                pg8::Gemm g{XN, (const pg8::bf16_t*)(ws + WS_WSIN) + (size_t)lp * 2048 * 2048, M, D, D}; pg8::StaticOrder S; S.init(M, D, G, bx);
                pg8::EpiS5In E{(pg8::bf16_t*)(ws + WS_XL), (pg8::bf16_t*)(ws + WS_XC)};
                pg8::gemm_phase<pg8::EpiS5In, pg8::StaticOrder, true, true>(lds + RING_OFF, g, S, E);
            }
            SEAM(ps + 0);
            if (RUN(ps + 1)) {
                pg8::Gemm g{(const pg8::bf16_t*)(ws + WS_XL), (const pg8::bf16_t*)(ws + WS_M2T) + (size_t)lp * SG * 256 * 256, SG * 1024, 256, 256, 512}; pg8::GroupOrder S; S.init(G, vcu);
                pg8::EpiS5State E{(pg8::bf16_t*)(ws + WS_SL)};
                pg8::gemm_phase<pg8::EpiS5State, pg8::GroupOrder, true, true>(lds + RING_OFF, g, S, E);
                s5_ctx_gemm<false>(args, lp, vcu, G);
            }
            SEAM(ps + 1);
            if (RUN(ps + 2)) s5_carry_phase(args, lp, bx, G);
            SEAM(ps + 2);
            if (RUN(ps + 3)) {
                pg8::Gemm g{(const pg8::bf16_t*)(ws + WS_XL), (const pg8::bf16_t*)(ws + WS_MOUTT) + (size_t)lp * SG * 256 * 512, SG * 1024, 256, 512, 512}; pg8::GroupOrder S; S.init(G, vcu);
                pg8::EpiS5Out E{(pg8::bf16_t*)(ws + WS_Z)};
                pg8::gemm_phase<pg8::EpiS5Out, pg8::GroupOrder, true, true>(lds + RING_OFF, g, S, E);
                s5_ctx_gemm<true>(args, lp, vcu, G);
            }
            SEAM(ps + 3);
#endif
            if (RUN(ps + 4)) {
                pg8::Gemm g{(const pg8::bf16_t*)(ws + WS_Z), (const pg8::bf16_t*)(ws + WS_WGLU) + (size_t)lp * 4096 * 2048, M, 2 * D, D}; pg8::StaticOrder S; S.init(M, 2 * D, G, bx);
                pg8::EpiGluResid E{H, modl + 2 * D};
                pg8::gemm_phase<pg8::EpiGluResid, pg8::StaticOrder, true, true>(lds + RING_OFF, g, S, E);
            }
            SEAM(ps + 4);
            if (RUN(ps + 5)) norm_phase<false>(args, args.in[I_N2G] + layer * D, modl, 1, vcu, G);
            SEAM(ps + 5);
            if (RUN(ps + 6)) {
                pg8::Gemm g{XN, (const pg8::bf16_t*)(ws + WS_WF13) + (size_t)layer * 11264 * 2048, M, 2 * FF, D}; pg8::StaticOrder S; S.init(M, 2 * FF, G, bx);
                pg8::EpiSwiGLU E{(pg8::bf16_t*)(ws + WS_HID)};
                pg8::gemm_phase<pg8::EpiSwiGLU, pg8::StaticOrder, true, true>(lds + RING_OFF, g, S, E);
            }
            SEAM(ps + 6);
            if (RUN(ps + 7)) {
                pg8::Gemm g{(const pg8::bf16_t*)(ws + WS_HID), (const pg8::bf16_t*)(ws + WS_WF2) + (size_t)layer * 2048 * 5632, M, D, FF}; pg8::StaticOrder S; S.init(M, D, G, bx);
                pg8::EpiResid E{H, modl + 5 * D};
                pg8::gemm_phase<pg8::EpiResid, pg8::StaticOrder, true, true>(lds + RING_OFF, g, S, E);
            }
            SEAM(ps + 7);
            if (RUN(ps + 8)) {
                if (lp == 0) norm_phase<false>(args, args.in[I_N1G] + (layer + 1) * D, modl + 3 * 12288, 0, vcu, G);
                else final_phase(args, vcu, G);
            }
            SEAM(ps + 8);
        }
    }
#undef RUN
#undef SEAM
}

extern "C" void kernel_launch(void* const* d_in, const int* in_sizes, int n_in, void* d_out, int out_size, void* d_ws, size_t ws_size, hipStream_t stream) {
    static int grid = 0;
    if (grid == 0) {
        if (n_in != 28 || in_sizes[0] != ML * D || out_size != ML * D || ws_size < WS_END) {
            fprintf(stderr, "kernel_launch: unexpected problem (n_in %d, in0 %d, out %d, ws %zu, need ws >= %zu); nothing launched\n", n_in, n_in > 0 ? in_sizes[0] : -1, out_size, ws_size, (size_t)WS_END); grid = -1; return; }
        int dev = 0, cus = 0, per_cu = 0;
        if (hipGetDevice(&dev) != hipSuccess || hipDeviceGetAttribute(&cus, hipDeviceAttributeMultiprocessorCount, dev) != hipSuccess) { fprintf(stderr, "kernel_launch: device query failed\n"); grid = -1; return; }
        if (hipFuncSetAttribute((const void*)fwd_kernel, hipFuncAttributeMaxDynamicSharedMemorySize, LDS_BYTES) != hipSuccess) { fprintf(stderr, "kernel_launch: hipFuncSetAttribute failed\n"); grid = -1; return; }
        if (hipOccupancyMaxActiveBlocksPerMultiprocessor(&per_cu, (const void*)fwd_kernel, NTHR, LDS_BYTES) != hipSuccess || per_cu < 1) {
            fprintf(stderr, "kernel_launch: occupancy query reports %d workgroups per CU\n", per_cu); }
        (void)hipGetLastError();
        grid = cus;
    }
    if (grid < 0) return;
    if (hipMemsetAsync((char*)d_ws + WS_CTL, 0, CTL_ZERO_BYTES, stream) != hipSuccess) { fprintf(stderr, "kernel_launch: memset failed\n"); return; }
    Args a{};
    for (int i = 0; i < 28; ++i) a.in[i] = (const float*)d_in[i];
    a.out = (float*)d_out; a.ws = (unsigned char*)d_ws;
#if MK_ONE_LAUNCH
    a.ph_lo = 0; a.ph_hi = N_PHASES;
    hipLaunchKernelGGL(fwd_kernel, dim3(grid), dim3(NTHR), LDS_BYTES, stream, a);
#else
    for (int p = 0; p < N_PHASES; ++p) { a.ph_lo = p; a.ph_hi = p + 1; hipLaunchKernelGGL(fwd_kernel, dim3(grid), dim3(NTHR), LDS_BYTES, stream, a); }
#endif
    const hipError_t le = hipPeekAtLastError();
    if (le != hipSuccess) fprintf(stderr, "kernel_launch: launch failed: %s\n", hipGetErrorName(le));
}
```

Before: 8.678 ms.

## Split-K context-row GEMMs into fp32 slabs and drop dead context work in last layer

The residual GEMMs (gMLP out-projection and FFN down-projection) now run over latent rows only with the normal tiling. The 512 context rows are computed as a split-K GEMM whose partial sums go to an fp32 slab, and the following norm phase reduces and gates them. This targets the tail imbalance from a few context tiles with long K loops. For the last S5 layer, context rows are skipped in the GLU, norm and FFN GEMMs since context output is unused. Probe macros for repeating phases (PROBE_MASK, dry-run epilogues) are added but default off.

```diff
diff --git a/kernel.hip b/kernel.hip
--- a/kernel.hip
+++ b/kernel.hip
@@ -13,8 +13,8 @@
 __host__ __device__ __forceinline__ void stage_rc(int b, int& R, int& C) { const int st = b / 1024, sb = b % 1024, swz = sb ^ (((sb >> 9) & 1) << 5); R = (st >> 1) * 16 + swz / 64; C = (st & 1) * 32 + (swz % 64) / 2; }
 __host__ __device__ __forceinline__ int perm32(int rho) { const int n = rho >> 4, i = rho & 15; return 8 * (i >> 2) + 4 * n + (i & 3); }
 
-struct Unit { int pm, pn; };
-struct Gemm { const bf16_t* A; const bf16_t* Bt; int M, N, K; int lda; };
+struct Unit { int pm, pn; int koff; };
+struct Gemm { const bf16_t* A; const bf16_t* Bt; int M, N, K; int lda, ldb; };
 
 struct StaticOrder {
     int nM, nN, nwg, G, c;
@@ -23,7 +23,7 @@
         const long L = (long)i * G + c; if (L >= nwg) return false;
         int wgid = (int)L; { const int q = nwg / NXCD, r = nwg % NXCD, xcd = wgid % NXCD, off = wgid / NXCD; wgid = (xcd < r ? xcd * (q + 1) : r * (q + 1) + (xcd - r) * q) + off; }
         const int nig = WGM * nN, gid = wgid / nig, fm = gid * WGM, gsz = (nM - fm) < WGM ? (nM - fm) : WGM;
-        u.pm = fm + ((wgid % nig) % gsz); u.pn = (wgid % nig) / gsz; return true;
+        u.pm = fm + ((wgid % nig) % gsz); u.pn = (wgid % nig) / gsz; u.koff = 0; return true;
     }
     __device__ __forceinline__ void a_ready(const Unit&) const {}
     __device__ __forceinline__ void done(const Unit&) const {}
@@ -85,8 +85,9 @@
 };
 struct EpiResid {
     static constexpr bool PERM = false, AFTER_DRAIN = false;
-    float* H; const float* gate;
+    float* H; const float* gate; int dry;
     __device__ __forceinline__ void operator()(const f32x4 (&acc)[2][2][4][2], const Unit& u, int wr, int wc, int fr, int fq) const {
+        if (dry) return;
         const int row0 = u.pm * BM + wr * 64 + fr, col0 = u.pn * BM + wc * 32 + 4 * fq;
         const float* g = gate + row_set(u.pm) * (6 * 2048) + col0;
         f32x4 gv[2][2];
@@ -122,8 +123,9 @@
 };
 struct EpiGluResid {
     static constexpr bool PERM = false, AFTER_DRAIN = false;
-    float* H; const float* gate;
+    float* H; const float* gate; int dry;
     __device__ __forceinline__ void operator()(const f32x4 (&acc)[2][2][4][2], const Unit& u, int wr, int wc, int fr, int fq) const {
+        if (dry) return;
         const int row0 = u.pm * BM + wr * 64 + fr, col0 = u.pn * HALF + wc * 32 + 4 * fq;
         const float* g = gate + row_set(u.pm) * (6 * 2048) + col0;
         f32x4 gv[2];
@@ -144,7 +146,7 @@
 struct GroupOrder {
     int G, c;
     __host__ __device__ void init(int G_, int c_) { G = G_; c = c_; }
-    __host__ __device__ bool next(int i, Unit& u) const { const int L = i * G + c; if (L >= 512) return false; u.pm = L; u.pn = L >> 2; return true; }
+    __host__ __device__ bool next(int i, Unit& u) const { const int L = i * G + c; if (L >= 512) return false; u.pm = L; u.pn = L >> 2; u.koff = 0; return true; }
     __device__ __forceinline__ void a_ready(const Unit&) const {}
     __device__ __forceinline__ void done(const Unit&) const {}
 };
@@ -200,17 +202,41 @@
     }
 };
 
+struct SliceOrder {
+    int G, c, nsl, kbytes;
+    __host__ __device__ void init(int G_, int c_, int nsl_, int kslice) { G = G_; c = c_; nsl = nsl_; kbytes = kslice * 2; }
+    __host__ __device__ bool next(int i, Unit& u) const { const int L = i * G + c; if (L >= nsl * 16) return false; const int s = L >> 4, r = L & 15; u.pm = 64 + (r >> 3); u.pn = r & 7; u.koff = s * kbytes; return true; }
+    __device__ __forceinline__ void a_ready(const Unit&) const {}
+    __device__ __forceinline__ void done(const Unit&) const {}
+};
+struct EpiSlab {
+    static constexpr bool PERM = false, AFTER_DRAIN = false;
+    float* SLAB; int kbytes;
+    __device__ __forceinline__ void operator()(const f32x4 (&acc)[2][2][4][2], const Unit& u, int wr, int wc, int fr, int fq) const {
+        const int s = u.koff / kbytes, row0 = (u.pm - 64) * BM + wr * 64 + fr, col0 = u.pn * BM + wc * 32 + 4 * fq;
+        float* base = SLAB + (size_t)s * 512 * 2048;
+#pragma unroll
+        for (int ai = 0; ai < 2; ++ai)
+#pragma unroll
+            for (int m = 0; m < 4; ++m) { float* rowp = base + (size_t)(row0 + ai * HALF + m * 16) * 2048 + col0;
+#pragma unroll
+                for (int bj = 0; bj < 2; ++bj)
+#pragma unroll
+                    for (int n = 0; n < 2; ++n) *(f32x4*)(rowp + bj * HALF + n * 16) = acc[ai][bj][m][n]; }
+    }
+};
+
 template <class Epi, class Sched, bool ALIGN_EPI = false, bool SP2 = false>
 __device__ __forceinline__ void gemm_phase(PG8_LAS unsigned char* lds, const Gemm g, const Sched& S, const Epi& E) {
     int tid_ = threadIdx.x; asm volatile("" : "+v"(tid_));
     const int tid = tid_, wid = __builtin_amdgcn_readfirstlane(tid >> 6), lane = tid & 63, wr = wid >> 2, wc = wid & 3, fr = lane & 15, fq = lane >> 4;
-    const int K = g.K, nt = K / BK, lda = g.lda ? g.lda : K;
+    const int K = g.K, nt = K / BK, lda = g.lda ? g.lda : K, ldb = g.ldb ? g.ldb : K;
     unsigned voffA[2], voffB[2];
 #pragma unroll
     for (int i = 0; i < 2; ++i) { int R, C; stage_rc(tid * 16 + i * 8192, R, C); const int Rb = Epi::PERM ? ((R & ~31) + perm32(R & 31)) : R;
-        voffA[i] = (unsigned)(R * lda + C) * 2u; voffB[i] = (unsigned)(Rb * K + C) * 2u; }
+        voffA[i] = (unsigned)(R * lda + C) * 2u; voffB[i] = (unsigned)(Rb * ldb + C) * 2u; }
     const size_t kstep = (size_t)(BK * 2);
-    const size_t hstepB = (size_t)HALF * K * 2, hstepA = (size_t)HALF * lda * 2;
+    const size_t hstepB = (size_t)HALF * ldb * 2, hstepA = (size_t)HALF * lda * 2;
     const size_t tstepB = 2 * hstepB, tstepA = 2 * hstepA;
     const unsigned ldsw = (unsigned)wid * 1024u;
     const int aoff = lds_byte(wr * 64 + fr, fq * 8), boff = lds_byte(wc * 32 + fr, fq * 8);
@@ -238,7 +264,7 @@
 #pragma unroll
                 for (int n = 0; n < 2; ++n) acc[a][b][m][n] = (f32x4){0.f, 0.f, 0.f, 0.f};
     bf16x8 At[4][2], B0[2][2], B1[2][2];
-    const char* cA = (const char*)g.A + (size_t)cur.pm * tstepA; const char* cB = (const char*)g.Bt + (size_t)cur.pn * tstepB;
+    const char* cA = (const char*)g.A + (size_t)cur.pm * tstepA + cur.koff; const char* cB = (const char*)g.Bt + (size_t)cur.pn * tstepB + cur.koff;
     S.a_ready(cur);
     if constexpr (SP2) {
         PG8_STAGE(PG8_SB(0, 0), cB, voffB); PG8_STAGE(PG8_SB(0, 1), cB + hstepB, voffB); PG8_STAGE(PG8_SA(0, 0), cA, voffA); PG8_STAGE(PG8_SA(0, 1), cA + hstepA, voffA);
@@ -255,7 +281,7 @@
     }
     for (;;) {
         const bool has_next = S.next(ui + 1, nxt);
-        const char* nA = has_next ? (const char*)g.A + (size_t)nxt.pm * tstepA : cA; const char* nB = has_next ? (const char*)g.Bt + (size_t)nxt.pn * tstepB : cB;
+        const char* nA = has_next ? (const char*)g.A + (size_t)nxt.pm * tstepA + nxt.koff : cA; const char* nB = has_next ? (const char*)g.Bt + (size_t)nxt.pn * tstepB + nxt.koff : cB;
 #pragma unroll 1
         for (int t = 0; t < nt; t += 2) {
             const bool last = (t == nt - 2);
@@ -356,7 +382,8 @@
 constexpr size_t WS_MOUTT = WS_BIG + 396 * MiB;
 constexpr size_t WS_M2T = WS_MOUTT + 64 * MiB;
 constexpr size_t WS_A16 = WS_M2T + 32 * MiB;
-constexpr size_t WS_END = WS_A16 + 1 * MiB;
+constexpr size_t WS_SLAB = WS_A16 + 1 * MiB;
+constexpr size_t WS_END = WS_SLAB + 44 * MiB;
 #ifndef S5_NAIVE
 #define S5_NAIVE 0
 #endif
@@ -537,10 +564,10 @@
     }
 }
 
-template <bool INIT> __device__ __forceinline__ void norm_phase(const Args& a, const float* gain, const float* modl  , int which, int vcu, int G) {
+template <bool INIT> __device__ __forceinline__ void norm_phase(const Args& a, const float* gain, const float* modl  , int which, int vcu, int G, int nslab = 0, const float* sgate = nullptr, int mrows = M) {
     PHASE_IDS; const int gw = vcu * NWAVES + wave, ngw = G * NWAVES;
     float* H = (float*)(a.ws + WS_H); bf16* XN = (bf16*)(a.ws + WS_XN);
-    for (int row = gw; row < M; row += ngw) {
+    for (int row = gw; row < mrows; row += ngw) {
         const int set = row < ML ? (row >> 13) : 2;
         GAS f32x4* hr = (GAS f32x4*)(H + (size_t)row * D) + lane;
         f32x4 v[8];
@@ -566,6 +593,17 @@
         } else {
 #pragma unroll
             for (int j = 0; j < 8; ++j) v[j] = hr[64 * j];
+            if (nslab > 0 && row >= ML) {
+                const GAS f32x4* sp = (const GAS f32x4*)((const float*)(a.ws + WS_SLAB) + (size_t)(row - ML) * D) + lane; const GAS f32x4* gp2 = (const GAS f32x4*)sgate + lane;
+                f32x4 t[8];
+#pragma unroll
+                for (int j = 0; j < 8; ++j) t[j] = sp[64 * j];
+                for (int s = 1; s < nslab; ++s) {
+#pragma unroll
+                    for (int j = 0; j < 8; ++j) t[j] += sp[(size_t)s * (512 * D / 4) + 64 * j]; }
+#pragma unroll
+                for (int j = 0; j < 8; ++j) { v[j] += gp2[64 * j] * t[j]; hr[64 * j] = v[j]; }
+            }
         }
         float ss = 0.f;
 #pragma unroll
@@ -597,7 +635,7 @@
     }
 }
 
-__device__ __forceinline__ void sgu_phase(const Args& a, int gl  , LAS unsigned char* lds, int wg, int nwg) {
+__device__ __forceinline__ void sgu_phase(const Args& a, int gl  , LAS unsigned char* lds, int wg, int nwg, int dry) {
     PHASE_IDS;
     bf16* ZU = (bf16*)(a.ws + WS_ZU); const bf16* ZV = (const bf16*)(a.ws + WS_ZV); const float* VSTAT = (const float*)(a.ws + WS_VSTAT);
     const bf16* WSB = (const bf16*)(a.ws + WS_WSB) + (size_t)gl * 16 * 128 * 128;
@@ -637,7 +675,7 @@
             for (int ks = 0; ks < 8; ++ks) { const bf16x8 Af = ap[2 * ks]; acc = __builtin_amdgcn_mfma_f32_32x32x16_bf16(Af, Bf[ks], acc, 0, 0, 0); }
 #pragma unroll
             for (int r = 0; r < 16; ++r) { const int i = 32 * ib + (r & 3) + 8 * (r >> 2) + 4 * h; const float s = acc[r] + bs[hd * 128 + i];
-                GAS bf16* up = (GAS bf16*)ZU + (size_t)(r0 + i) * EA + gcol; *up = (bf16)f2bf(bf2f(*up) * s); }
+                GAS bf16* up = (GAS bf16*)ZU + (size_t)(r0 + i) * EA + gcol; const bf16 nv = (bf16)f2bf(bf2f(*up) * s); if (!dry) *up = nv; }
         }
         __syncthreads();
     }
@@ -820,12 +858,22 @@
     XcdBarrier bar; bar.bar = (unsigned*)(ws + WS_CTL) + CW_BAR; bar.x = 0; bar.st = nullptr;
     if (hi - lo > 1) bar = xcd_barrier_post((unsigned*)(ws + WS_CTL) + CW_BAR, MISC + 8);
 #define RUN(k) (lo <= (k) && (k) < hi)
-#define SEAM(k) do { if (RUN(k) && RUN((k) + 1)) xcd_barrier(bar); } while (0)
+#ifndef PROBE_MASK
+#define PROBE_MASK 0
+#endif
+#define REP(kind) for (int rep = 0, nrep = 1 + ((PROBE_MASK >> (kind)) & 1); rep < nrep; ++rep)
+#ifndef PROBE_WET
+#define PROBE_WET 0
+#endif
+#define GATE(p) ((PROBE_WET && rep) ? (const float*)(ws + WS_CTL + 512 * 1024) : (p))
+#define DRY (PROBE_WET ? 0 : rep)
+#define REPSYNC() do { if (rep + 1 < nrep) __syncthreads(); } while (0)
+#define SEAM(k) do { if (RUN(k) && RUN((k) + 1)) { xcd_barrier(bar); if ((PROBE_MASK >> 12) & 1) xcd_barrier(bar); } } while (0)
     float* H = (float*)(ws + WS_H); pg8::bf16_t* XN = (pg8::bf16_t*)(ws + WS_XN);
     const float* MOD = (const float*)(ws + WS_MOD);
 
 #ifndef NO_PRO
-    if (RUN(0)) {
+    if (RUN(0)) REP(0) {
         adaln_items(args, lds, vcu, G);
         transpose_items(args, lds, vcu, G);
         small_prologue(args, vcu, G);
@@ -833,10 +881,11 @@
         __syncthreads();
         s5_precompute(args, lds, vcu, G);
 #endif
+        REPSYNC();
     }
 #endif
     SEAM(0);
-    if (RUN(1)) norm_phase<true>(args, args.in[I_N1G], MOD, 0, vcu, G);
+    if (RUN(1)) REP(1) norm_phase<true>(args, args.in[I_N1G], MOD, 0, vcu, G);
     SEAM(1);
 
 #ifdef UNROLL_LP
@@ -848,41 +897,54 @@
         const int pb = 2 + lp * 16;
         {
             const int layer = 2 * lp; const float* modl = MOD + (size_t)layer * 3 * 12288;
-            if (RUN(pb + 0)) {
+            if (RUN(pb + 0)) { REP(2) {
                 pg8::Gemm g{XN, (const pg8::bf16_t*)(ws + WS_WGIN) + (size_t)lp * 8192 * 2048, M, 8192, D}; pg8::StaticOrder S; S.init(M, 8192, G, bx);
                 pg8::EpiG1 E{(pg8::bf16_t*)(ws + WS_ZU), (pg8::bf16_t*)(ws + WS_ZV), (float*)(ws + WS_VSTAT)};
                 pg8::gemm_phase<pg8::EpiG1, pg8::StaticOrder, true, true>(lds + RING_OFF, g, S, E);
+                REPSYNC(); }
             }
             SEAM(pb + 0);
             #ifndef NO_SGU
-            if (RUN(pb + 1)) sgu_phase(args, lp, lds, bx, G);
+            if (RUN(pb + 1)) REP(3) sgu_phase(args, lp, lds, bx, G, rep);
 #endif
             SEAM(pb + 1);
-            if (RUN(pb + 2)) {
-                pg8::Gemm g{(const pg8::bf16_t*)(ws + WS_ZU), (const pg8::bf16_t*)(ws + WS_WGOUT) + (size_t)lp * 2048 * 4096, M, D, EA}; pg8::StaticOrder S; S.init(M, D, G, bx);
-                pg8::EpiResid E{H, modl + 2 * D};
+            if (RUN(pb + 2)) { REP(4) {
+                pg8::Gemm g{(const pg8::bf16_t*)(ws + WS_ZU), (const pg8::bf16_t*)(ws + WS_WGOUT) + (size_t)lp * 2048 * 4096, ML, D, EA}; pg8::StaticOrder S; S.init(ML, D, G, bx);
+                pg8::EpiResid E{H, GATE(modl + 2 * D), DRY};
                 pg8::gemm_phase<pg8::EpiResid, pg8::StaticOrder, true, true>(lds + RING_OFF, g, S, E);
+                __syncthreads();
+                pg8::Gemm gc{(const pg8::bf16_t*)(ws + WS_ZU), (const pg8::bf16_t*)(ws + WS_WGOUT) + (size_t)lp * 2048 * 4096, M, D, 512, EA, EA}; pg8::SliceOrder SS; SS.init(G, bx, 8, 512);
+                pg8::EpiSlab ES{(float*)(ws + WS_SLAB), 1024};
+                pg8::gemm_phase<pg8::EpiSlab, pg8::SliceOrder, true, true>(lds + RING_OFF, gc, SS, ES);
+                REPSYNC(); }
             }
             SEAM(pb + 2);
-            if (RUN(pb + 3)) norm_phase<false>(args, args.in[I_N2G] + layer * D, modl, 1, vcu, G);
+            if (RUN(pb + 3)) REP(1) norm_phase<false>(args, args.in[I_N2G] + layer * D, modl, 1, vcu, G, rep ? 0 : 8, modl + 2 * 12288 + 2 * D);
             SEAM(pb + 3);
-            if (RUN(pb + 4)) {
+            if (RUN(pb + 4)) { REP(5) {
                 pg8::Gemm g{XN, (const pg8::bf16_t*)(ws + WS_WF13) + (size_t)layer * 11264 * 2048, M, 2 * FF, D}; pg8::StaticOrder S; S.init(M, 2 * FF, G, bx);
                 pg8::EpiSwiGLU E{(pg8::bf16_t*)(ws + WS_HID)};
                 pg8::gemm_phase<pg8::EpiSwiGLU, pg8::StaticOrder, true, true>(lds + RING_OFF, g, S, E);
+                REPSYNC(); }
             }
             SEAM(pb + 4);
-            if (RUN(pb + 5)) {
-                pg8::Gemm g{(const pg8::bf16_t*)(ws + WS_HID), (const pg8::bf16_t*)(ws + WS_WF2) + (size_t)layer * 2048 * 5632, M, D, FF}; pg8::StaticOrder S; S.init(M, D, G, bx);
-                pg8::EpiResid E{H, modl + 5 * D};
+            if (RUN(pb + 5)) { REP(6) {
+                pg8::Gemm g{(const pg8::bf16_t*)(ws + WS_HID), (const pg8::bf16_t*)(ws + WS_WF2) + (size_t)layer * 2048 * 5632, ML, D, FF}; pg8::StaticOrder S; S.init(ML, D, G, bx);
+                pg8::EpiResid E{H, GATE(modl + 5 * D), DRY};
                 pg8::gemm_phase<pg8::EpiResid, pg8::StaticOrder, true, true>(lds + RING_OFF, g, S, E);
+                if (true) { __syncthreads();
+                pg8::Gemm gc{(const pg8::bf16_t*)(ws + WS_HID), (const pg8::bf16_t*)(ws + WS_WF2) + (size_t)layer * 2048 * 5632, M, D, 512, FF, FF}; pg8::SliceOrder SS; SS.init(G, bx, 11, 512);
+                pg8::EpiSlab ES{(float*)(ws + WS_SLAB), 1024};
+                pg8::gemm_phase<pg8::EpiSlab, pg8::SliceOrder, true, true>(lds + RING_OFF, gc, SS, ES); }
+                REPSYNC(); }
             }
             SEAM(pb + 5);
-            if (RUN(pb + 6)) norm_phase<false>(args, args.in[I_N1G] + (layer + 1) * D, modl + 3 * 12288, 0, vcu, G);
+            if (RUN(pb + 6)) REP(1) norm_phase<false>(args, args.in[I_N1G] + (layer + 1) * D, modl + 3 * 12288, 0, vcu, G, rep ? 0 : 11, modl + 2 * 12288 + 5 * D);
             SEAM(pb + 6);
         }
         {
             const int layer = 2 * lp + 1; const float* modl = MOD + (size_t)layer * 3 * 12288; const int ps = pb + 7;
+            const int Mrows = lp == 0 ? M : ML;
 #if S5_NAIVE
             if (RUN(ps + 0)) {
                 pg8::Gemm g{XN, (const pg8::bf16_t*)(ws + WS_WSIN) + (size_t)lp * 2048 * 2048, M, D, D}; pg8::StaticOrder S; S.init(M, D, G, bx);
@@ -896,51 +958,61 @@
             SEAM(ps + 2);
             SEAM(ps + 3);
 #else
-            if (RUN(ps + 0)) {
+            if (RUN(ps + 0)) { REP(7) {
                 pg8::Gemm g{XN, (const pg8::bf16_t*)(ws + WS_WSIN) + (size_t)lp * 2048 * 2048, M, D, D}; pg8::StaticOrder S; S.init(M, D, G, bx);
                 pg8::EpiS5In E{(pg8::bf16_t*)(ws + WS_XL), (pg8::bf16_t*)(ws + WS_XC)};
                 pg8::gemm_phase<pg8::EpiS5In, pg8::StaticOrder, true, true>(lds + RING_OFF, g, S, E);
+                REPSYNC(); }
             }
             SEAM(ps + 0);
-            if (RUN(ps + 1)) {
+            if (RUN(ps + 1)) { REP(8) {
                 pg8::Gemm g{(const pg8::bf16_t*)(ws + WS_XL), (const pg8::bf16_t*)(ws + WS_M2T) + (size_t)lp * SG * 256 * 256, SG * 1024, 256, 256, 512}; pg8::GroupOrder S; S.init(G, vcu);
                 pg8::EpiS5State E{(pg8::bf16_t*)(ws + WS_SL)};
                 pg8::gemm_phase<pg8::EpiS5State, pg8::GroupOrder, true, true>(lds + RING_OFF, g, S, E);
                 s5_ctx_gemm<false>(args, lp, vcu, G);
+                REPSYNC(); }
             }
             SEAM(ps + 1);
-            if (RUN(ps + 2)) s5_carry_phase(args, lp, bx, G);
+            if (RUN(ps + 2)) REP(9) s5_carry_phase(args, lp, bx, G);
             SEAM(ps + 2);
-            if (RUN(ps + 3)) {
+            if (RUN(ps + 3)) { REP(10) {
                 pg8::Gemm g{(const pg8::bf16_t*)(ws + WS_XL), (const pg8::bf16_t*)(ws + WS_MOUTT) + (size_t)lp * SG * 256 * 512, SG * 1024, 256, 512, 512}; pg8::GroupOrder S; S.init(G, vcu);
                 pg8::EpiS5Out E{(pg8::bf16_t*)(ws + WS_Z)};
                 pg8::gemm_phase<pg8::EpiS5Out, pg8::GroupOrder, true, true>(lds + RING_OFF, g, S, E);
                 s5_ctx_gemm<true>(args, lp, vcu, G);
+                REPSYNC(); }
             }
             SEAM(ps + 3);
 #endif
-            if (RUN(ps + 4)) {
-                pg8::Gemm g{(const pg8::bf16_t*)(ws + WS_Z), (const pg8::bf16_t*)(ws + WS_WGLU) + (size_t)lp * 4096 * 2048, M, 2 * D, D}; pg8::StaticOrder S; S.init(M, 2 * D, G, bx);
-                pg8::EpiGluResid E{H, modl + 2 * D};
+            if (RUN(ps + 4)) { REP(11) {
+                pg8::Gemm g{(const pg8::bf16_t*)(ws + WS_Z), (const pg8::bf16_t*)(ws + WS_WGLU) + (size_t)lp * 4096 * 2048, Mrows, 2 * D, D}; pg8::StaticOrder S; S.init(Mrows, 2 * D, G, bx);
+                pg8::EpiGluResid E{H, GATE(modl + 2 * D), DRY};
                 pg8::gemm_phase<pg8::EpiGluResid, pg8::StaticOrder, true, true>(lds + RING_OFF, g, S, E);
+                REPSYNC(); }
             }
             SEAM(ps + 4);
-            if (RUN(ps + 5)) norm_phase<false>(args, args.in[I_N2G] + layer * D, modl, 1, vcu, G);
+            if (RUN(ps + 5)) REP(1) norm_phase<false>(args, args.in[I_N2G] + layer * D, modl, 1, vcu, G, 0, nullptr, Mrows);
             SEAM(ps + 5);
-            if (RUN(ps + 6)) {
-                pg8::Gemm g{XN, (const pg8::bf16_t*)(ws + WS_WF13) + (size_t)layer * 11264 * 2048, M, 2 * FF, D}; pg8::StaticOrder S; S.init(M, 2 * FF, G, bx);
+            if (RUN(ps + 6)) { REP(5) {
+                pg8::Gemm g{XN, (const pg8::bf16_t*)(ws + WS_WF13) + (size_t)layer * 11264 * 2048, Mrows, 2 * FF, D}; pg8::StaticOrder S; S.init(Mrows, 2 * FF, G, bx);
                 pg8::EpiSwiGLU E{(pg8::bf16_t*)(ws + WS_HID)};
                 pg8::gemm_phase<pg8::EpiSwiGLU, pg8::StaticOrder, true, true>(lds + RING_OFF, g, S, E);
+                REPSYNC(); }
             }
             SEAM(ps + 6);
-            if (RUN(ps + 7)) {
-                pg8::Gemm g{(const pg8::bf16_t*)(ws + WS_HID), (const pg8::bf16_t*)(ws + WS_WF2) + (size_t)layer * 2048 * 5632, M, D, FF}; pg8::StaticOrder S; S.init(M, D, G, bx);
-                pg8::EpiResid E{H, modl + 5 * D};
+            if (RUN(ps + 7)) { REP(6) {
+                pg8::Gemm g{(const pg8::bf16_t*)(ws + WS_HID), (const pg8::bf16_t*)(ws + WS_WF2) + (size_t)layer * 2048 * 5632, ML, D, FF}; pg8::StaticOrder S; S.init(ML, D, G, bx);
+                pg8::EpiResid E{H, GATE(modl + 5 * D), DRY};
                 pg8::gemm_phase<pg8::EpiResid, pg8::StaticOrder, true, true>(lds + RING_OFF, g, S, E);
+                if (lp == 0) { __syncthreads();
+                pg8::Gemm gc{(const pg8::bf16_t*)(ws + WS_HID), (const pg8::bf16_t*)(ws + WS_WF2) + (size_t)layer * 2048 * 5632, M, D, 512, FF, FF}; pg8::SliceOrder SS; SS.init(G, bx, 11, 512);
+                pg8::EpiSlab ES{(float*)(ws + WS_SLAB), 1024};
+                pg8::gemm_phase<pg8::EpiSlab, pg8::SliceOrder, true, true>(lds + RING_OFF, gc, SS, ES); }
+                REPSYNC(); }
             }
             SEAM(ps + 7);
             if (RUN(ps + 8)) {
-                if (lp == 0) norm_phase<false>(args, args.in[I_N1G] + (layer + 1) * D, modl + 3 * 12288, 0, vcu, G);
+                REP(1) if (lp == 0) norm_phase<false>(args, args.in[I_N1G] + (layer + 1) * D, modl + 3 * 12288, 0, vcu, G, rep ? 0 : 11, modl + 2 * 12288 + 5 * D);
                 else final_phase(args, vcu, G);
             }
             SEAM(ps + 8);
```

Result: faster. 8.255 ms (-4.9%).
